# Kernel tuning notes

Measured on AMD Instinct MI355X. Metric: run time of the kernel, lower is better.

Reference implementation:

```python
"""Two-layer hybrid backbone for a diffusion / flow-matching generator over latent tokens.

The residual stream holds latent tokens x (BATCH, SEQ, D_MODEL) and context tokens ctx (BATCH, CTX_LEN, D_MODEL).
Both pass through the SAME layer weights. Latent tokens are modulated adaLN-style by SiLU(c) (c: (BATCH, D_MODEL));
context tokens by SiLU(c_ctx) (c_ctx: (D_MODEL,)) through the same per-layer linear map.
Even layers: one combined input projection feeding (A) multi-head latent attention (low-rank q / kv compression,
decoupled rotary key with 2-D axial rotary over the latent grid, QK-norm) and (B) a short gated depthwise
width-3 convolution; head-group outputs are concatenated into one output projection.
Odd layers: (C) Fourier token mixing: per channel group, real part of the orthonormal 2-D DFT over
(positions, group channels), followed by a linear map.
Every layer is followed by a dense SwiGLU FFN. Latent queries attend in one softmax to all latent keys plus all
context keys; context queries attend to context keys only; convolution and Fourier treat the two sequences separately.
Output: latent stream (BATCH, SEQ, D_MODEL).
"""
import jax, jax.numpy as jnp
from jax import lax

D_MODEL = 1024
BATCH = 2
SEQ = 8192
DEPTH = 2

GRID_W = 64
CTX_LEN = 256
N_EVEN = (DEPTH + 1) // 2
N_ODD = DEPTH // 2

MLA_HEADS = 8
QK_NOPE_DIM = 64
QK_ROPE_DIM = 32
QK_HEAD_DIM = QK_NOPE_DIM + QK_ROPE_DIM
V_HEAD_DIM = 64
Q_LORA_RANK = 384
KV_LORA_RANK = 256
QK_SCALE = QK_HEAD_DIM ** -0.5
ROPE_BASE = 10000.0
BLOCK_Q = 128
CONV_GROUPS = 8
CONV_GROUP_DIM = 64
CONV_DIM = CONV_GROUPS * CONV_GROUP_DIM
CONV_WIDTH = 3
CONV_OFFSET = Q_LORA_RANK + KV_LORA_RANK + QK_ROPE_DIM
IN_PROJ_DIM = CONV_OFFSET + 3 * CONV_DIM
MIX_OUT_DIM = MLA_HEADS * V_HEAD_DIM + CONV_DIM
FOURIER_GROUPS = 4
FOURIER_GROUP_DIM = D_MODEL // FOURIER_GROUPS
D_FF = ((8 * D_MODEL + 3 * 256 - 1) // (3 * 256)) * 256
EPS = 1e-6


def rmsnorm(x, g):
    xf = x.astype(jnp.float32)
    y = xf * lax.rsqrt(jnp.mean(xf * xf, axis=-1, keepdims=True) + EPS)
    return (y * g.astype(jnp.float32)).astype(x.dtype)


def axial_angles(T):
    rows = T // GRID_W
    row = jnp.broadcast_to(jnp.arange(rows)[:, None], (rows, GRID_W)).reshape(-1).astype(jnp.float32)
    col = jnp.broadcast_to(jnp.arange(GRID_W)[None, :], (rows, GRID_W)).reshape(-1).astype(jnp.float32)
    half = QK_ROPE_DIM // 2
    inv = 1.0 / (ROPE_BASE ** (jnp.arange(0, half, 2, dtype=jnp.float32) / half))
    return row[:, None] * inv, col[:, None] * inv


def rotate(x, ang):
    cos = jnp.cos(ang)[:, None, :].astype(x.dtype)
    sin = jnp.sin(ang)[:, None, :].astype(x.dtype)
    x1, x2 = jnp.split(x, 2, axis=-1)
    return jnp.concatenate([x1 * cos - x2 * sin, x2 * cos + x1 * sin], axis=-1)


def axial_rope(x, ang_row, ang_col):
    half = QK_ROPE_DIM // 2
    return jnp.concatenate([rotate(x[..., :half], ang_row), rotate(x[..., half:], ang_col)], axis=-1)


def mla_qkv(proj, q_norm_g, kv_norm_g, w_uq, w_ukv, q_gain, k_gain, angles):
    B, T, _ = proj.shape
    cq = proj[..., :Q_LORA_RANK]
    ckv = proj[..., Q_LORA_RANK:Q_LORA_RANK + KV_LORA_RANK]
    k_pe = proj[..., Q_LORA_RANK + KV_LORA_RANK:CONV_OFFSET]
    q = (rmsnorm(cq, q_norm_g) @ w_uq).reshape(B, T, MLA_HEADS, QK_HEAD_DIM)
    kv = (rmsnorm(ckv, kv_norm_g) @ w_ukv).reshape(B, T, MLA_HEADS, QK_NOPE_DIM + V_HEAD_DIM)
    k_nope, v = kv[..., :QK_NOPE_DIM], kv[..., QK_NOPE_DIM:]
    k = jnp.concatenate([k_nope, jnp.broadcast_to(k_pe[:, :, None, :], (B, T, MLA_HEADS, QK_ROPE_DIM))], axis=-1)
    q = rmsnorm(q, q_gain)
    k = rmsnorm(k, k_gain)
    if angles is not None:
        ang_row, ang_col = angles
        q = jnp.concatenate([q[..., :QK_NOPE_DIM], axial_rope(q[..., QK_NOPE_DIM:], ang_row, ang_col)], axis=-1)
        k = jnp.concatenate([k[..., :QK_NOPE_DIM], axial_rope(k[..., QK_NOPE_DIM:], ang_row, ang_col)], axis=-1)
    return q, k, v


def attend(q, k, v):
    s = jnp.einsum('bqhd,bkhd->bhqk', q, k, preferred_element_type=jnp.float32) * QK_SCALE
    p = jax.nn.softmax(s, axis=-1)
    return jnp.einsum('bhqk,bkhd->bqhd', p.astype(v.dtype), v)


def attend_blocked(q, k, v):
    B, S, H, D = q.shape
    nb = S // BLOCK_Q
    qb = q.reshape(B, nb, BLOCK_Q, H, D).transpose(1, 0, 2, 3, 4)
    ob = lax.map(lambda qi: attend(qi, k, v), qb)
    return ob.transpose(1, 0, 2, 3, 4).reshape(B, S, H * V_HEAD_DIM)


def short_conv(p, conv_w):
    b_gate, c_gate, u = jnp.split(p, 3, axis=-1)
    z = c_gate * u
    T = z.shape[1]
    zp = jnp.pad(z, ((0, 0), (1, 1), (0, 0)))
    y = zp[:, 0:T] * conv_w[0] + zp[:, 1:T + 1] * conv_w[1] + zp[:, 2:T + 2] * conv_w[2]
    return b_gate * y


def even_mixer(h_lat, h_ctx, w_in, q_norm_g, kv_norm_g, w_uq, w_ukv, q_gain, k_gain, conv_w, w_o, with_ctx_out):
    B, S, _ = h_lat.shape
    L = h_ctx.shape[1]
    p_lat = h_lat @ w_in
    p_ctx = h_ctx @ w_in
    q_l, k_l, v_l = mla_qkv(p_lat, q_norm_g, kv_norm_g, w_uq, w_ukv, q_gain, k_gain, axial_angles(S))
    q_c, k_c, v_c = mla_qkv(p_ctx, q_norm_g, kv_norm_g, w_uq, w_ukv, q_gain, k_gain, None)
    k_all = jnp.concatenate([k_l, k_c], axis=1)
    v_all = jnp.concatenate([v_l, v_c], axis=1)
    a_l = attend_blocked(q_l, k_all, v_all)
    s_l = short_conv(p_lat[..., CONV_OFFSET:], conv_w)
    out_l = jnp.concatenate([a_l, s_l], axis=-1) @ w_o
    if not with_ctx_out:
        return out_l, None
    a_c = attend(q_c, k_c, v_c).reshape(B, L, MLA_HEADS * V_HEAD_DIM)
    s_c = short_conv(p_ctx[..., CONV_OFFSET:], conv_w)
    out_c = jnp.concatenate([a_c, s_c], axis=-1) @ w_o
    return out_l, out_c


def fourier_mixer(h, w_f):
    B, T, _ = h.shape
    hg = h.astype(jnp.float32).reshape(B, T, FOURIER_GROUPS, FOURIER_GROUP_DIM)
    f = jnp.fft.fft2(hg, axes=(1, 3), norm="ortho").real
    return f.reshape(B, T, D_MODEL).astype(h.dtype) @ w_f


def swiglu(h, w1, w3, w2):
    return (jax.nn.silu(h @ w1) * (h @ w3)) @ w2


def ada(cvec, w, b):
    return jnp.split(jax.nn.silu(cvec) @ w + b, 6, axis=-1)


def setup_inputs(seed: int = 0) -> dict:
    key = jax.random.key(seed)
    ks = jax.random.split(key, 24)
    nrm = jax.random.normal
    f32 = jnp.float32
    D = D_MODEL
    return {
        "x": nrm(ks[0], (BATCH, SEQ, D), f32),
        "c": nrm(ks[1], (BATCH, D), f32),
        "ctx": nrm(ks[2], (BATCH, CTX_LEN, D), f32),
        "c_ctx": nrm(ks[3], (D,), f32),
        "ada_w": nrm(ks[4], (DEPTH, D, 6 * D), f32) * D ** -0.5,
        "ada_b": nrm(ks[5], (DEPTH, 6 * D), f32) * 0.01,
        "norm1_g": 1.0 + 0.02 * nrm(ks[6], (DEPTH, D), f32),
        "norm2_g": 1.0 + 0.02 * nrm(ks[7], (DEPTH, D), f32),
        "w_in": nrm(ks[8], (N_EVEN, D, IN_PROJ_DIM), f32) * D ** -0.5,
        "q_norm_g": 1.0 + 0.02 * nrm(ks[9], (N_EVEN, Q_LORA_RANK), f32),
        "kv_norm_g": 1.0 + 0.02 * nrm(ks[10], (N_EVEN, KV_LORA_RANK), f32),
        "w_uq": nrm(ks[11], (N_EVEN, Q_LORA_RANK, MLA_HEADS * QK_HEAD_DIM), f32) * Q_LORA_RANK ** -0.5,
        "w_ukv": nrm(ks[12], (N_EVEN, KV_LORA_RANK, MLA_HEADS * (QK_NOPE_DIM + V_HEAD_DIM)), f32) * KV_LORA_RANK ** -0.5,
        "q_gain": 1.0 + 0.02 * nrm(ks[13], (N_EVEN, QK_HEAD_DIM), f32),
        "k_gain": 1.0 + 0.02 * nrm(ks[14], (N_EVEN, QK_HEAD_DIM), f32),
        "conv_w": nrm(ks[15], (N_EVEN, CONV_WIDTH, CONV_DIM), f32) * CONV_WIDTH ** -0.5,
        "w_o": nrm(ks[16], (N_EVEN, MIX_OUT_DIM, D), f32) * MIX_OUT_DIM ** -0.5,
        "w_fourier": nrm(ks[17], (N_ODD, D, D), f32) * D ** -0.5,
        "ffn_w1": nrm(ks[18], (DEPTH, D, D_FF), f32) * D ** -0.5,
        "ffn_w3": nrm(ks[19], (DEPTH, D, D_FF), f32) * D ** -0.5,
        "ffn_w2": nrm(ks[20], (DEPTH, D_FF, D), f32) * D_FF ** -0.5,
    }


def reference(x, c, ctx, c_ctx, ada_w, ada_b, norm1_g, norm2_g, w_in, q_norm_g, kv_norm_g, w_uq, w_ukv,
              q_gain, k_gain, conv_w, w_o, w_fourier, ffn_w1, ffn_w3, ffn_w2):
    for i in range(DEPTH):
        last = i == DEPTH - 1
        j = i // 2
        sh1, sc1, g1, sh2, sc2, g2 = [m[:, None, :] for m in ada(c, ada_w[i], ada_b[i])]
        csh1, csc1, cg1, csh2, csc2, cg2 = ada(c_ctx, ada_w[i], ada_b[i])
        h_l = rmsnorm(x, norm1_g[i]) * (1 + sc1) + sh1
        if i % 2 == 0:
            h_c = rmsnorm(ctx, norm1_g[i]) * (1 + csc1) + csh1
            out_l, out_c = even_mixer(h_l, h_c, w_in[j], q_norm_g[j], kv_norm_g[j], w_uq[j], w_ukv[j],
                                      q_gain[j], k_gain[j], conv_w[j], w_o[j], not last)
        else:
            out_l = fourier_mixer(h_l, w_fourier[j])
            out_c = None
            if not last:
                h_c = rmsnorm(ctx, norm1_g[i]) * (1 + csc1) + csh1
                out_c = fourier_mixer(h_c, w_fourier[j])
        x = x + g1 * out_l
        x = x + g2 * swiglu(rmsnorm(x, norm2_g[i]) * (1 + sc2) + sh2, ffn_w1[i], ffn_w3[i], ffn_w2[i])
        if not last:
            ctx = ctx + cg1 * out_c
            ctx = ctx + cg2 * swiglu(rmsnorm(ctx, norm2_g[i]) * (1 + csc2) + csh2, ffn_w1[i], ffn_w3[i], ffn_w2[i])
    return x
```

## Files before the change

### kernel.hip

```cpp
#include <hip/hip_runtime.h>
#include <hip/hip_cooperative_groups.h>
#include <cstdio>
#include <cstdint>
namespace cg = cooperative_groups;
#ifndef PROBE_SYNC
#define PROBE_SYNC 1
#endif
#ifndef PROBE_ATTN
#define PROBE_ATTN 1
#endif
#ifndef PROBE_FFNUP
#define PROBE_FFNUP 1
#endif

#define LAS __attribute__((address_space(3)))
typedef unsigned short bf16_t;
typedef short bf16x8 __attribute__((ext_vector_type(8)));
typedef short s16x4 __attribute__((ext_vector_type(4)));
typedef float f32x4 __attribute__((ext_vector_type(4)));
typedef float f32x16 __attribute__((ext_vector_type(16)));
typedef unsigned u32x4 __attribute__((ext_vector_type(4)));
typedef unsigned u32x2 __attribute__((ext_vector_type(2)));

constexpr int DM = 1024, SEQ = 8192, ML = 16384, MC = 512, MT = ML + MC;
constexpr int NINP = 2304, NIN = 2208, QR = 384, KVR = 256, NH = 8, DQK = 96, DFF = 2816, NKEY = 8448;
constexpr float EPS = 1e-6f;
constexpr float QSC = 0.10206207261596575f * 1.4426950408889634f;

constexpr size_t MiB = 1u << 20;
constexpr size_t WS_MOD = 1 * MiB;
constexpr size_t WS_WIN = 2 * MiB;
constexpr size_t WS_WUQ = WS_WIN + (size_t)NINP * 1024 * 2;
constexpr size_t WS_WUKV = WS_WUQ + (size_t)768 * 384 * 2;
constexpr size_t WS_WO = WS_WUKV + (size_t)1024 * 256 * 2;
constexpr size_t WS_WF = WS_WO + 2 * MiB;
constexpr size_t WS_WC = WS_WF + 2 * MiB;
constexpr size_t WS_D256 = WS_WC + 4 * MiB;
constexpr size_t WS_W1D = WS_D256 + 262144;
constexpr size_t WS_W2D = WS_W1D + 131072;
constexpr size_t WS_W13 = WS_W2D + 65536;
constexpr size_t W13_BYTES = (size_t)2 * DFF * 1024 * 2;
constexpr size_t WS_W2 = WS_W13 + 2 * W13_BYTES;
constexpr size_t W2_BYTES = (size_t)1024 * DFF * 2;
constexpr size_t WS_WEND = WS_W2 + 2 * W2_BYTES;
static_assert(WS_WEND <= 56 * MiB, "weights");
constexpr size_t WS_A = 56 * MiB;
constexpr size_t WS_B = 89 * MiB;
constexpr size_t WS_Q = WS_B;
constexpr size_t WS_KV = WS_B + 24 * MiB;
constexpr size_t WS_C = 164 * MiB;
constexpr size_t WS_CQN = WS_C;
constexpr size_t WS_CKVN = WS_C + 12 * MiB + 512 * 1024;
constexpr size_t WS_KF = WS_C;
constexpr size_t WS_VT = WS_C + 25 * MiB;
constexpr size_t WS_KPE = 206 * MiB;
constexpr size_t WS_H = WS_B;
constexpr size_t WS_Z1 = WS_B;
constexpr size_t WS_G2 = WS_B + 64 * MiB;
constexpr size_t WS_END = 256 * MiB;

__device__ __forceinline__ unsigned f2bf(float f) { unsigned u = __builtin_bit_cast(unsigned, f); return (u + 0x7fffu + ((u >> 16) & 1u)) >> 16; }
__device__ __forceinline__ unsigned pk2(float lo, float hi) { return f2bf(lo) | (f2bf(hi) << 16); }
__device__ __forceinline__ float bflo(unsigned w) { return __builtin_bit_cast(float, w << 16); }
__device__ __forceinline__ float bfhi(unsigned w) { return __builtin_bit_cast(float, w & 0xffff0000u); }
__device__ __forceinline__ float bf1(bf16_t h) { return __builtin_bit_cast(float, (unsigned)h << 16); }
__device__ __forceinline__ unsigned cvt_pk_bf16(float lo, float hi) { unsigned r; asm volatile("v_cvt_pk_bf16_f32 %0, %1, %2" : "=v"(r) : "v"(lo), "v"(hi)); return r; }
__device__ __forceinline__ float wave_sum(float v) {
#pragma unroll
    for (int o = 1; o < 64; o <<= 1) v += __shfl_xor(v, o);
    return v;
}
__device__ __forceinline__ float sin_rev(float r) { return __builtin_amdgcn_sinf(r); }
__device__ __forceinline__ float cos_rev(float r) { return __builtin_amdgcn_cosf(r); }
__device__ __forceinline__ float silu_f(float x) { return x * __builtin_amdgcn_rcpf(1.0f + __builtin_amdgcn_exp2f(-1.4426950408889634f * x)); }
#define LDS_WAIT() asm volatile("s_waitcnt lgkmcnt(0)" ::: "memory")

namespace pg8 {
constexpr int BM = 256, BK = 64, HALF = 128, HTB = HALF * BK * 2, STAGE_BYTES = 8 * HTB, NXCD = 8, WGM = 8;
__host__ __device__ __forceinline__ int lds_byte(int r, int c) { const int st = (r >> 4) * 2 + (c >> 5), rr = r & 15, cc = c & 31, ob = rr * 64 + cc * 2; return st * 1024 + (ob ^ (((ob >> 9) & 1) << 5)); }
__host__ __device__ __forceinline__ void stage_rc(int b, int& R, int& C) { const int st = b / 1024, sb = b % 1024, swz = sb ^ (((sb >> 9) & 1) << 5); R = (st >> 1) * 16 + swz / 64; C = (st & 1) * 32 + (swz % 64) / 2; }
__host__ __device__ __forceinline__ int perm32(int rho) { const int n = rho >> 4, i = rho & 15; return 8 * (i >> 2) + 4 * n + (i & 3); }

__device__ __forceinline__ void glds16s(const char* sbase, unsigned voff, unsigned lds_dst) { unsigned keep;
    asm volatile("s_mov_b32 %0, m0\n\ts_mov_b32 m0, %3\n\ts_nop 0\n\tglobal_load_lds_dwordx4 %1, %2\n\ts_mov_b32 m0, %0" : "=&s"(keep) : "v"(voff), "s"(sbase), "s"(lds_dst) : "memory"); }
struct Unit { int pm, pn; };
struct StaticOrder {
    int nM, nN, nwg, G, c;
    __device__ void init(int M, int N, int G_, int c_) { nM = M / BM; nN = N / BM; nwg = nM * nN; G = G_; c = c_; }
    __device__ bool next(int i, Unit& u) const {
        const long L = (long)i * G + c; if (L >= nwg) return false;
        int wgid = (int)L; { const int q = nwg / NXCD, r = nwg % NXCD, xcd = wgid % NXCD, off = wgid / NXCD; wgid = (xcd < r ? xcd * (q + 1) : r * (q + 1) + (xcd - r) * q) + off; }
        const int nig = WGM * nN, gid = wgid / nig, fm = gid * WGM, gsz = (nM - fm) < WGM ? (nM - fm) : WGM;
        u.pm = fm + ((wgid % nig) % gsz); u.pn = (wgid % nig) / gsz; return true;
    }
};
struct ProbStd {
    const char* A; const char* B; int K; unsigned rsA, rsB; size_t hsA, hsB, tsA, tsB;
    __device__ __forceinline__ const char* a_base(const Unit& u) const { return A + (size_t)u.pm * tsA; }
    __device__ __forceinline__ const char* b_base(const Unit& u) const { return B + (size_t)u.pn * tsB; }
};
__device__ __forceinline__ ProbStd make_std(const void* A, int lda, const void* B, int ldb, int K) {
    ProbStd p; p.A = (const char*)A; p.B = (const char*)B; p.K = K; p.rsA = lda * 2; p.rsB = ldb * 2;
    p.hsA = (size_t)128 * lda * 2; p.hsB = (size_t)128 * ldb * 2; p.tsA = 2 * p.hsA; p.tsB = 2 * p.hsB; return p;
}

template <class Epi, class Prob, bool ALIGN_EPI>
__device__ __forceinline__ void gemm_phase(LAS unsigned char* lds, const Prob& P, const StaticOrder& S, const Epi& E) {
    int tid = threadIdx.x; asm volatile("" : "+v"(tid));
    const int wid = __builtin_amdgcn_readfirstlane(tid >> 6), lane = tid & 63, wr = wid >> 2, wc = wid & 3, fr = lane & 15, fq = lane >> 4;
    const int nt = P.K / BK;
    unsigned voffA[2], voffB[2];
#pragma unroll
    for (int i = 0; i < 2; ++i) { int R, C; stage_rc(tid * 16 + i * 8192, R, C); const int Rb = (R & ~31) + perm32(R & 31);
        voffA[i] = (unsigned)R * P.rsA + (unsigned)C * 2u; voffB[i] = (unsigned)Rb * P.rsB + (unsigned)C * 2u; }
    const size_t kstep = (size_t)(BK * 2);
    const size_t hstepA = P.hsA, hstepB = P.hsB;
    const unsigned ldsw = (unsigned)wid * 1024u;
    const unsigned lds0 = (unsigned)(size_t)lds;
    const int aoff = lds_byte(wr * 64 + fr, fq * 8), boff = lds_byte(wc * 32 + fr, fq * 8);
#define PG8_SA(b, h) (((b) * 2 + (h)) * HTB)
#define PG8_SB(b, h) ((4 + (b) * 2 + (h)) * HTB)
#define PG8_STAGE(bufoff, gbase, voff) do { _Pragma("unroll") for (int _i = 0; _i < 2; ++_i) \
        glds16s((gbase), (voff)[_i], lds0 + (unsigned)(bufoff) + ldsw + _i * 8192u); } while (0)
#define PG8_LDA(dst, b, h) do { _Pragma("unroll") for (int m = 0; m < 4; ++m) _Pragma("unroll") for (int k = 0; k < 2; ++k) dst[m][k] = *(const LAS bf16x8*)(lds + PG8_SA(b, h) + aoff + m * 2048 + k * 1024); } while (0)
#define PG8_LDB(dst, b, h) do { _Pragma("unroll") for (int n = 0; n < 2; ++n) _Pragma("unroll") for (int k = 0; k < 2; ++k) dst[n][k] = *(const LAS bf16x8*)(lds + PG8_SB(b, h) + boff + n * 2048 + k * 1024); } while (0)
#define PG8_MMA(ai, bj, At, Bt) do { __builtin_amdgcn_s_setprio(1); _Pragma("unroll") for (int m = 0; m < 4; ++m) _Pragma("unroll") for (int n = 0; n < 2; ++n) _Pragma("unroll") for (int k = 0; k < 2; ++k) \
        acc[ai][bj][m][n] = __builtin_amdgcn_mfma_f32_16x16x32_bf16(Bt[n][k], At[m][k], acc[ai][bj][m][n], 0, 0, 0); __builtin_amdgcn_s_setprio(0); } while (0)
#define PG8_WAIT_V(n) asm volatile("s_waitcnt vmcnt(" #n ")" ::: "memory")
#define PG8_WAIT_L(n) asm volatile("s_waitcnt lgkmcnt(" #n ")" ::: "memory")
#define PG8_BAR __builtin_amdgcn_s_barrier()
#define PG8_SCHED __builtin_amdgcn_sched_barrier(0)
    Unit cur, nxt; int ui = 0;
    if (!S.next(0, cur)) return;
    f32x4 acc[2][2][4][2];
#pragma unroll
    for (int a = 0; a < 2; ++a)
#pragma unroll
        for (int b = 0; b < 2; ++b)
#pragma unroll
            for (int m = 0; m < 4; ++m)
#pragma unroll
                for (int n = 0; n < 2; ++n) acc[a][b][m][n] = (f32x4){0.f, 0.f, 0.f, 0.f};
    bf16x8 At[4][2], B0[2][2], B1[2][2];
    const char* cA = P.a_base(cur); const char* cB = P.b_base(cur);
    PG8_STAGE(PG8_SB(0, 0), cB, voffB); PG8_STAGE(PG8_SB(0, 1), cB + hstepB, voffB); PG8_STAGE(PG8_SA(0, 0), cA, voffA); PG8_STAGE(PG8_SA(0, 1), cA + hstepA, voffA);
    if (wr == 1) PG8_BAR;
    PG8_WAIT_V(2); PG8_BAR;
    PG8_STAGE(PG8_SB(1, 0), cB + kstep, voffB); PG8_STAGE(PG8_SA(1, 0), cA + kstep, voffA); PG8_STAGE(PG8_SB(1, 1), cB + hstepB + kstep, voffB);
    PG8_WAIT_V(6); PG8_BAR;
    for (;;) {
        const bool has_next = S.next(ui + 1, nxt);
        const char* nA = has_next ? P.a_base(nxt) : cA; const char* nB = has_next ? P.b_base(nxt) : cB;
        for (int t = 0; t < nt; t += 2) {
            const bool last = (t == nt - 2);
            const char* a1 = cA + (size_t)(t + 1) * kstep;
            const char* a2 = last ? nA : cA + (size_t)(t + 2) * kstep; const char* b2 = last ? nB : cB + (size_t)(t + 2) * kstep;
            const char* a3 = a2 + kstep; const char* b3 = b2 + kstep;
            PG8_LDB(B0, 0, 0); PG8_LDB(B1, 0, 1); PG8_SCHED; PG8_LDA(At, 0, 0); PG8_STAGE(PG8_SA(1, 1), a1 + hstepA, voffA);
            PG8_WAIT_V(8); PG8_WAIT_L(0); PG8_BAR; PG8_MMA(0, 0, At, B0); PG8_MMA(0, 1, At, B1); PG8_BAR; PG8_SCHED;
            PG8_LDA(At, 0, 1); PG8_STAGE(PG8_SB(0, 0), b2, voffB); PG8_STAGE(PG8_SB(0, 1), b2 + hstepB, voffB); PG8_STAGE(PG8_SA(0, 0), a2, voffA);
            PG8_WAIT_V(8); PG8_WAIT_L(0); PG8_BAR; PG8_MMA(1, 0, At, B0); PG8_MMA(1, 1, At, B1); PG8_BAR; PG8_SCHED;
            PG8_LDB(B0, 1, 0); PG8_LDB(B1, 1, 1); PG8_SCHED; PG8_LDA(At, 1, 0); PG8_STAGE(PG8_SA(0, 1), a2 + hstepA, voffA);
            PG8_WAIT_V(8); PG8_WAIT_L(0); PG8_BAR; PG8_MMA(0, 0, At, B0); PG8_MMA(0, 1, At, B1); PG8_BAR; PG8_SCHED;
            PG8_LDA(At, 1, 1); PG8_STAGE(PG8_SB(1, 0), b3, voffB); PG8_STAGE(PG8_SB(1, 1), b3 + hstepB, voffB); PG8_STAGE(PG8_SA(1, 0), a3, voffA);
            PG8_WAIT_V(8); PG8_WAIT_L(0); PG8_BAR; PG8_MMA(1, 0, At, B0); PG8_MMA(1, 1, At, B1); PG8_BAR; PG8_SCHED;
        }
        if constexpr (ALIGN_EPI) { if (wr == 0) PG8_BAR; }
        { int fr_ = fr, fq_ = fq; asm volatile("" : "+v"(fr_), "+v"(fq_)); E(acc, cur, wr, wc, fr_, fq_); }
        if (!has_next) break;
#pragma unroll
        for (int a = 0; a < 2; ++a)
#pragma unroll
            for (int b = 0; b < 2; ++b)
#pragma unroll
                for (int m = 0; m < 4; ++m)
#pragma unroll
                    for (int n = 0; n < 2; ++n) acc[a][b][m][n] = (f32x4){0.f, 0.f, 0.f, 0.f};
        cur = nxt; cA = nA; cB = nB; ++ui;
        if constexpr (ALIGN_EPI) { if (wr == 1) PG8_BAR; }
    }
    PG8_WAIT_V(0);
    if constexpr (!ALIGN_EPI) { if (wr == 0) PG8_BAR; }
    PG8_BAR;
#undef PG8_SA
#undef PG8_SB
#undef PG8_STAGE
#undef PG8_LDA
#undef PG8_LDB
#undef PG8_MMA
#undef PG8_WAIT_V
#undef PG8_WAIT_L
#undef PG8_BAR
#undef PG8_SCHED
}

typedef f32x4 Acc[2][2][4][2];
struct EpiBf16 {
    bf16_t* O; int ldc;
    __device__ __forceinline__ void operator()(const Acc& acc, const Unit& u, int wr, int wc, int fr, int fq) const {
        const int row0 = u.pm * BM + wr * 64 + fr, col0 = u.pn * BM + wc * 32 + 8 * fq;
#pragma unroll
        for (int ai = 0; ai < 2; ++ai)
#pragma unroll
            for (int m = 0; m < 4; ++m) { bf16_t* rowp = O + (size_t)(row0 + ai * HALF + m * 16) * ldc + col0;
#pragma unroll
                for (int bj = 0; bj < 2; ++bj) { const f32x4 v0 = acc[ai][bj][m][0], v1 = acc[ai][bj][m][1];
                    u32x4 w; w.x = cvt_pk_bf16(v0[0], v0[1]); w.y = cvt_pk_bf16(v0[2], v0[3]); w.z = cvt_pk_bf16(v1[0], v1[1]); w.w = cvt_pk_bf16(v1[2], v1[3]);
                    *(u32x4*)(rowp + bj * HALF) = w; } }
    }
};
struct EpiResid {
    const float* res; float* out; const float* gate0; int gstride;
    __device__ __forceinline__ void operator()(const Acc& acc, const Unit& u, int wr, int wc, int fr, int fq) const {
        const int row0 = u.pm * BM + wr * 64 + fr, col0 = u.pn * BM + wc * 32 + 8 * fq;
        const float* gp = gate0 + (size_t)(u.pm >> 5) * gstride + col0;
        f32x4 g[2][2];
#pragma unroll
        for (int bj = 0; bj < 2; ++bj)
#pragma unroll
            for (int n = 0; n < 2; ++n) g[bj][n] = *(const f32x4*)(gp + bj * HALF + 4 * n);
#pragma unroll
        for (int ai = 0; ai < 2; ++ai)
#pragma unroll
            for (int m = 0; m < 4; ++m) { const size_t off = (size_t)(row0 + ai * HALF + m * 16) * 1024 + col0;
#pragma unroll
                for (int bj = 0; bj < 2; ++bj)
#pragma unroll
                    for (int n = 0; n < 2; ++n) { const f32x4 r = *(const f32x4*)(res + off + bj * HALF + 4 * n);
                        *(f32x4*)(out + off + bj * HALF + 4 * n) = r + g[bj][n] * acc[ai][bj][m][n]; } }
    }
};
struct EpiSwiglu {
    bf16_t* H;
    __device__ __forceinline__ void operator()(const Acc& acc, const Unit& u, int wr, int wc, int fr, int fq) const {
        const int row0 = u.pm * BM + wr * 64 + fr, col0 = u.pn * HALF + wc * 32 + 8 * fq;
#pragma unroll
        for (int ai = 0; ai < 2; ++ai)
#pragma unroll
            for (int m = 0; m < 4; ++m) { bf16_t* rowp = H + (size_t)(row0 + ai * HALF + m * 16) * DFF + col0;
                f32x4 h0, h1;
#pragma unroll
                for (int j = 0; j < 4; ++j) { h0[j] = silu_f(acc[ai][0][m][0][j]) * acc[ai][1][m][0][j]; h1[j] = silu_f(acc[ai][0][m][1][j]) * acc[ai][1][m][1][j]; }
                u32x4 w; w.x = cvt_pk_bf16(h0[0], h0[1]); w.y = cvt_pk_bf16(h0[2], h0[3]); w.z = cvt_pk_bf16(h1[0], h1[1]); w.w = cvt_pk_bf16(h1[2], h1[3]);
                *(u32x4*)rowp = w; }
    }
};
struct EpiG1 {
    bf16_t* Z1;
    __device__ __forceinline__ void operator()(const Acc& acc, const Unit& u, int wr, int wc, int fr, int fq) const {
        const unsigned b = u.pn >> 5, q = u.pn & 31, ns0 = wc * 32 + 8 * fq;
        const unsigned j0 = u.pm * BM + wr * 64 + fr;
        const unsigned cs = j0 >> 10;
        bf16_t* base = Z1 + ((size_t)(b * 1024u) * 64u * 256u + (size_t)(2u * q) * 256u + cs * 128u + ns0);
#pragma unroll
        for (int ai = 0; ai < 2; ++ai)
#pragma unroll
            for (int m = 0; m < 4; ++m) { const unsigned ch = (j0 + ai * HALF + m * 16) & 1023u; bf16_t* rp = base + (size_t)ch * (64u * 256u);
#pragma unroll
                for (int bj = 0; bj < 2; ++bj) { const f32x4 v0 = acc[ai][bj][m][0], v1 = acc[ai][bj][m][1];
                    u32x4 w; w.x = cvt_pk_bf16(v0[0], v0[1]); w.y = cvt_pk_bf16(v0[2], v0[3]); w.z = cvt_pk_bf16(v1[0], v1[1]); w.w = cvt_pk_bf16(v1[2], v1[3]);
                    *(u32x4*)(rp + bj * 256) = w; }
                asm volatile("" ::: "memory"); }
    }
};
struct EpiG2 {
    bf16_t* G2;
    __device__ __forceinline__ void operator()(const Acc& acc, const Unit& u, int wr, int wc, int fr, int fq) const {
        const unsigned rho00 = u.pn * BM + wc * 32 + 8 * fq;
#pragma unroll
        for (int m = 0; m < 4; ++m) { const unsigned ka = wr * 64 + m * 16 + fr; const float kaf = (float)ka * (1.0f / 8192.0f);
#pragma unroll
            for (int bj = 0; bj < 2; ++bj) { const unsigned rho0 = rho00 + bj * HALF, bc = rho0 >> 6, nf0 = rho0 & 63u;
                bf16_t* dp = G2 + ((size_t)(bc * 128u + ka) * 128u + nf0);
#pragma unroll
                for (int n = 0; n < 2; ++n) { const f32x4 gr = acc[0][bj][m][n], gi = acc[1][bj][m][n]; f32x4 o_r, o_i;
#pragma unroll
                    for (int j = 0; j < 4; ++j) { const float rev = (float)(nf0 + 4 * n + j) * kaf; const float c = cos_rev(rev), s = sin_rev(rev);
                        o_r[j] = gr[j] * c + gi[j] * s; o_i[j] = gi[j] * c - gr[j] * s; }
                    u32x2 wre, wim; wre.x = cvt_pk_bf16(o_r[0], o_r[1]); wre.y = cvt_pk_bf16(o_r[2], o_r[3]); wim.x = cvt_pk_bf16(o_i[0], o_i[1]); wim.y = cvt_pk_bf16(o_i[2], o_i[3]);
                    *(u32x2*)(dp + 4 * n) = wre; *(u32x2*)(dp + 64 + 4 * n) = wim;
                    asm volatile("" ::: "memory"); } } }
    }
};
struct EpiG3 {
    float* out; const float* gate0; int gstride;
    __device__ __forceinline__ void operator()(const Acc& acc, const Unit& u, int wr, int wc, int fr, int fq) const {
        if (wr != 0) return;
        const int chblk = u.pn & 3, ka = (u.pn >> 2) & 127, b = u.pn >> 9, ch0 = chblk * 256 + wc * 32 + 8 * fq;
        const float* gp = gate0 + (size_t)b * gstride + ch0;
#pragma unroll
        for (int m = 0; m < 4; ++m) { const int kb = m * 16 + fr; const size_t off = ((size_t)b * 8192 + ka + 128 * kb) * 1024 + ch0;
#pragma unroll
            for (int bj = 0; bj < 2; ++bj)
#pragma unroll
                for (int n = 0; n < 2; ++n) { const f32x4 g = *(const f32x4*)(gp + bj * HALF + 4 * n); const f32x4 r = *(const f32x4*)(out + off + bj * HALF + 4 * n);
                    *(f32x4*)(out + off + bj * HALF + 4 * n) = r + g * acc[0][bj][m][n]; } }
    }
};
struct ProbWc {
    const char* WfT; const char* D; int K; unsigned rsA, rsB; size_t hsA, hsB;
    __device__ __forceinline__ const char* a_base(const Unit& u) const { return WfT + ((size_t)(u.pm & 3) * 256 * 1024 + (size_t)u.pn * 256) * 2; }
    __device__ __forceinline__ const char* b_base(const Unit& u) const { return D + (size_t)(u.pm >> 2) * 256 * 256 * 2; }
};
struct ProbG1 {
    const char* WcT; const char* XN; int K; unsigned rsA, rsB; size_t hsA, hsB;
    __device__ __forceinline__ const char* a_base(const Unit& u) const { return WcT + (size_t)u.pm * 256 * 1024 * 2; }
    __device__ __forceinline__ const char* b_base(const Unit& u) const { return XN + ((size_t)(u.pn >> 5) * 8192 + 2 * (u.pn & 31)) * 2048; }
};
struct ProbG3 {
    const char* W2d; const char* G2; int K; unsigned rsA, rsB; size_t hsA, hsB;
    __device__ __forceinline__ const char* a_base(const Unit&) const { return W2d; }
    __device__ __forceinline__ const char* b_base(const Unit& u) const { const int chblk = u.pn & 3, ka = (u.pn >> 2) & 127, b = u.pn >> 9;
        return G2 + (((size_t)(b * 1024 + chblk * 256) * 128 + ka) * 128) * 2; }
};
}

#define RLX_AGENT __ATOMIC_RELAXED, __HIP_MEMORY_SCOPE_AGENT
#define XB_TMO      128
#define XB_XCNT(j)  (256  + 64 * (j))
#define XB_XSUB(j)  (1280 + 64 * (j))
#define XB_XGEN(j)  (2304 + 64 * (j))
#define XB_TOP      3328
#define XB_TOPGEN   3392
#define XCD_BAR_WORDS 3456
#define XB_SPIN_CAP (1u << 18)

__device__ __forceinline__ unsigned xb_ld(unsigned* p)              { return __hip_atomic_load(p, __ATOMIC_RELAXED, __HIP_MEMORY_SCOPE_AGENT); }
__device__ __forceinline__ unsigned xb_add(unsigned* p, unsigned v) { return __hip_atomic_fetch_add(p, v, __ATOMIC_RELAXED, __HIP_MEMORY_SCOPE_AGENT); }
__device__ __forceinline__ unsigned xb_xcc_id() { return (unsigned)__builtin_amdgcn_s_getreg((3 << 11) | 20) & 0xFu; }
#define XB_SPIN(cond, bar) do { unsigned _sp = 0; while (cond) { __builtin_amdgcn_s_sleep(1); \
    if ((++_sp & 255u) == 0u) { if (xb_ld(&(bar)[XB_TMO])) break; if (_sp > XB_SPIN_CAP) { atomicAdd(&(bar)[XB_TMO], 1u); break; } } } } while (0)

struct XcdBarrier {
    unsigned* bar; unsigned x;
    volatile LAS unsigned* st;
};

__device__ __forceinline__ XcdBarrier xcd_barrier_post(unsigned* bar, volatile LAS unsigned* st) {
    XcdBarrier b; b.bar = bar; b.x = xb_xcc_id(); b.st = st;
    if (threadIdx.x == 0) (void)xb_add(&bar[XB_XCNT(b.x)], 1u);
    return b;
}
__device__ __forceinline__ void xcd_barrier_complete(unsigned* bar, unsigned x, unsigned& nloc, unsigned& nx) {
    const unsigned G = gridDim.x * gridDim.y * gridDim.z;
    unsigned sum, cnt, mine, sp = 0u;
    for (;;) {
        sum = 0u; cnt = 0u; mine = 0u;
#pragma unroll
        for (unsigned j = 0; j < 16; ++j) { const unsigned c = xb_ld(&bar[XB_XCNT(j)]); sum += c; cnt += (c > 0u) ? 1u : 0u; mine = (j == x) ? c : mine; }
        if (sum == G) break;
        __builtin_amdgcn_s_sleep(1);
        if ((++sp & 255u) == 0u) { if (xb_ld(&bar[XB_TMO])) break; if (sp > XB_SPIN_CAP) { atomicAdd(&bar[XB_TMO], 1u); break; } }
    }
    nloc = mine > 0u ? mine : 1u; nx = cnt > 0u ? cnt : 1u;
}

__device__ __forceinline__ void xcd_barrier(const XcdBarrier& b) {
    asm volatile("s_waitcnt vmcnt(0)" ::: "memory");
    __syncthreads();
    if (threadIdx.x == 0) {
        unsigned* bar = b.bar;
        __builtin_amdgcn_s_waitcnt(0);
        unsigned nloc = b.st[0], nx = b.st[1];
        if (nloc == 0u) { xcd_barrier_complete(bar, b.x, nloc, nx); b.st[0] = nloc; b.st[1] = nx; }
        const unsigned old = xb_add(&bar[XB_XSUB(b.x)], 1u);
        const unsigned gen = old / nloc;
        if (old + 1u == (gen + 1u) * nloc) {
            __builtin_amdgcn_fence(__ATOMIC_RELEASE, "agent");
            asm volatile("s_waitcnt vmcnt(0)" ::: "memory");
            const unsigned og = xb_add(&bar[XB_TOP], 1u);
            const unsigned tg = og / nx;
            if (og + 1u == (tg + 1u) * nx) xb_add(&bar[XB_TOPGEN], 1u);
            else XB_SPIN(xb_ld(&bar[XB_TOPGEN]) == tg, bar);
            __builtin_amdgcn_fence(__ATOMIC_ACQUIRE, "agent");
            xb_add(&bar[XB_XGEN(b.x)], 1u);
            asm volatile("s_waitcnt vmcnt(0)" ::: "memory");
        } else {
            XB_SPIN(xb_ld(&bar[XB_XGEN(b.x)]) == gen, bar);
            __builtin_amdgcn_fence(__ATOMIC_ACQUIRE, "agent");
            asm volatile("s_waitcnt vmcnt(0)" ::: "memory");
        }
    }
    __syncthreads();
}
struct Args {
    const float* in[21]; float* out; unsigned char* ws;
};
constexpr int NWAVES = 8, NTHR = 512;
constexpr int LDS_BYTES = 147456;

__device__ __forceinline__ void ada_item(const Args& a, int item, LAS unsigned char* lds, int tid, int lane, int wave) {
    const int layer = item / 96, n0 = (item % 96) * 64;
    LAS float* sil = (LAS float*)lds; LAS float* red = sil + 3072;
    const float* c = a.in[1]; const float* cc = a.in[3];
    for (int i = tid; i < 3072; i += NTHR) { const int v = i >> 10, k = i & 1023; const float cv = (v < 2) ? c[v * 1024 + k] : cc[k]; sil[i] = cv / (1.0f + __expf(-cv)); }
    __syncthreads();
    const float* W = a.in[4] + (size_t)layer * 1024 * 6144 + n0 + lane;
    float a0 = 0.f, a1 = 0.f, a2 = 0.f; const int k0 = wave * 128;
#pragma unroll 8
    for (int kk = 0; kk < 128; ++kk) { const int k = k0 + kk; const float w = W[(size_t)k * 6144]; a0 += sil[k] * w; a1 += sil[1024 + k] * w; a2 += sil[2048 + k] * w; }
    red[(wave * 3 + 0) * 64 + lane] = a0; red[(wave * 3 + 1) * 64 + lane] = a1; red[(wave * 3 + 2) * 64 + lane] = a2;
    __syncthreads();
    if (tid < 192) { const int v = tid >> 6, l = tid & 63; float s = a.in[5][layer * 6144 + n0 + l];
#pragma unroll
        for (int w = 0; w < 8; ++w) s += red[(w * 3 + v) * 64 + l];
        ((float*)(a.ws + WS_MOD))[(layer * 3 + v) * 6144 + n0 + l] = s; }
    __syncthreads();
}
__device__ __forceinline__ void transpose_item(const float* W, int N, bf16_t* WT, int ldk, int k0, int n0, int drow0, LAS float* scr, int lane) {
#pragma unroll 8
    for (int i = 0; i < 32; ++i) { const int kk = 2 * i + (lane >> 5); scr[kk * 33 + (lane & 31)] = W[(size_t)(k0 + kk) * N + n0 + (lane & 31)]; }
    LDS_WAIT(); asm volatile("" ::: "memory");
    const int c = lane & 7;
#pragma unroll
    for (int j = 0; j < 4; ++j) { const int n = (lane >> 3) + 8 * j; const LAS float* s = scr + (8 * c) * 33 + n;
        u32x4 o; o.x = pk2(s[0 * 33], s[1 * 33]); o.y = pk2(s[2 * 33], s[3 * 33]); o.z = pk2(s[4 * 33], s[5 * 33]); o.w = pk2(s[6 * 33], s[7 * 33]);
        *(u32x4*)(WT + (size_t)(drow0 + n) * ldk + k0 + 8 * c) = o; }
    LDS_WAIT(); asm volatile("" ::: "memory");
}
__device__ __forceinline__ void p0_prologue(const Args& a, LAS unsigned char* lds, int tid, int lane, int wave) {
    asm volatile("" : "+v"(lane), "+v"(tid));
    unsigned char* ws = a.ws;
    if (blockIdx.x < 192) ada_item(a, blockIdx.x, lds, tid, lane, wave);
    LAS float* scr = (LAS float*)(lds + wave * 16384);
    const int gw = blockIdx.x * NWAVES + wave, NGW = gridDim.x * NWAVES;
    constexpr int I_IN = 16 * 69, I_UQ = 6 * 24, I_UKV = 4 * 32, I_O = 512, I_F = 512, I_13 = 16 * 88, I_2 = 44 * 32;
    constexpr int NITEMS = I_IN + I_UQ + I_UKV + I_O + I_F + 2 * (2 * I_13 + I_2);
    for (int it = gw; it < NITEMS; it += NGW) {
        int r = it;
        if (r < I_IN) { const int kb = r / 69, nb = r % 69; transpose_item(a.in[8], NIN, (bf16_t*)(ws + WS_WIN), 1024, 64 * kb, 32 * nb, 32 * nb, scr, lane); continue; } r -= I_IN;
        if (r < I_UQ) { const int kb = r / 24, nb = r % 24; transpose_item(a.in[11], 768, (bf16_t*)(ws + WS_WUQ), 384, 64 * kb, 32 * nb, 32 * nb, scr, lane); continue; } r -= I_UQ;
        if (r < I_UKV) { const int kb = r / 32, nb = r % 32; transpose_item(a.in[12], 1024, (bf16_t*)(ws + WS_WUKV), 256, 64 * kb, 32 * nb, 32 * nb, scr, lane); continue; } r -= I_UKV;
        if (r < I_O) { const int kb = r / 32, nb = r % 32; transpose_item(a.in[16], 1024, (bf16_t*)(ws + WS_WO), 1024, 64 * kb, 32 * nb, 32 * nb, scr, lane); continue; } r -= I_O;
        if (r < I_F) { const int kb = r / 32, nb = r % 32; transpose_item(a.in[17], 1024, (bf16_t*)(ws + WS_WF), 1024, 64 * kb, 32 * nb, 32 * nb, scr, lane); continue; } r -= I_F;
        const int layer = r / (2 * I_13 + I_2); r -= layer * (2 * I_13 + I_2);
        if (r < 2 * I_13) { const int s = r / I_13; r -= s * I_13; const int kb = r / 88, nb = r % 88, n0 = 32 * nb;
            transpose_item(a.in[s ? 19 : 18] + (size_t)layer * 1024 * DFF, DFF, (bf16_t*)(ws + WS_W13 + layer * W13_BYTES), 1024, 64 * kb, n0, 256 * (n0 >> 7) + 128 * s + (n0 & 127), scr, lane); continue; }
        r -= 2 * I_13;
        { const int kb = r / 32, nb = r % 32; transpose_item(a.in[20] + (size_t)layer * DFF * 1024, 1024, (bf16_t*)(ws + WS_W2 + layer * W2_BYTES), DFF, 64 * kb, 32 * nb, 32 * nb, scr, lane); }
    }
    const int gt = blockIdx.x * NTHR + tid, NGT = gridDim.x * NTHR;
    { unsigned* z = (unsigned*)(ws + WS_WIN + (size_t)NIN * 1024 * 2); for (int i = gt; i < 96 * 1024 / 2; i += NGT) z[i] = 0u; }
    { bf16_t* d = (bf16_t*)(ws + WS_D256);
      for (int i = gt; i < 131072; i += NGT) { const int cs = i >> 16, c = (i >> 8) & 255, cp = i & 255; const float rev = (float)((c * cp) & 255) * (1.0f / 256.0f);
          const float v = cs ? -sin_rev(rev) : cos_rev(rev); d[i] = (bf16_t)f2bf(v * 0.0625f); } }
    { bf16_t* d = (bf16_t*)(ws + WS_W1D);
      for (int i = gt; i < 65536; i += NGT) { const int row = i >> 8, col = i & 255, ro = row >> 7, ka = row & 127, ri = col >> 7, n = col & 127; const float rev = (float)((n * ka) & 127) * (1.0f / 128.0f);
          const float c = cos_rev(rev), s = sin_rev(rev); const float v = (ro == 0) ? (ri == 0 ? c : s) : (ri == 0 ? -s : c); d[i] = (bf16_t)f2bf(v * 0.08838834764831845f); } }
    { bf16_t* d = (bf16_t*)(ws + WS_W2D);
      for (int i = gt; i < 32768; i += NGT) { const int row = i >> 7, col = i & 127, ri = col >> 6, n2 = col & 63; float v = 0.f;
          if (row < 64) { const float rev = (float)((n2 * row) & 63) * (1.0f / 64.0f); v = (ri == 0 ? cos_rev(rev) : sin_rev(rev)) * 0.125f; }
          d[i] = (bf16_t)f2bf(v); } }
}

__device__ __forceinline__ void norm_row(const float* xrow, bf16_t* orow, const float* g, const float* sc, const float* sh, int lane) {
    const f32x4* xr = (const f32x4*)xrow + lane;
    f32x4 v[4]; float s = 0.f;
#pragma unroll
    for (int j = 0; j < 4; ++j) { v[j] = xr[64 * j]; s += (v[j].x * v[j].x + v[j].y * v[j].y) + (v[j].z * v[j].z + v[j].w * v[j].w); }
    const float rstd = rsqrtf(wave_sum(s) * (1.0f / 1024.0f) + EPS);
    u32x2* o8 = (u32x2*)orow + lane;
#pragma unroll
    for (int j = 0; j < 4; ++j) { const f32x4 gg = ((const f32x4*)g)[64 * j + lane], cc = ((const f32x4*)sc)[64 * j + lane], hh = ((const f32x4*)sh)[64 * j + lane];
        const f32x4 y = v[j] * rstd * gg * (cc + 1.0f) + hh; u32x2 w; w.x = pk2(y.x, y.y); w.y = pk2(y.z, y.w); o8[64 * j] = w; }
}
__device__ __forceinline__ void norm_pass(const float* src, int nrows, bf16_t* dst, const float* g, const float* mod, int sh_chunk, int vfixed, int lane, int wave) {
    asm volatile("" : "+v"(lane));
    const int gw = blockIdx.x * NWAVES + wave, NGW = gridDim.x * NWAVES;
    for (int r = gw; r < nrows; r += NGW) { const int v = vfixed >= 0 ? vfixed : (r >> 13); const float* mv = mod + v * 6144 + sh_chunk * 1024;
        norm_row(src + (size_t)r * 1024, dst + (size_t)r * 1024, g, mv + 1024, mv, lane); }
}

__device__ __forceinline__ float sumsq8(u32x4 c) { float s = 0.f;
#pragma unroll
    for (int i = 0; i < 4; ++i) { const float a = bflo(c[i]), b = bfhi(c[i]); s += a * a + b * b; } return s; }
__device__ __forceinline__ u32x4 scale8(u32x4 c, float r, const float* g) { const f32x4 g0 = *(const f32x4*)g, g1 = *(const f32x4*)(g + 4); u32x4 o;
    o.x = pk2(bflo(c.x) * r * g0.x, bfhi(c.x) * r * g0.y); o.y = pk2(bflo(c.y) * r * g0.z, bfhi(c.y) * r * g0.w);
    o.z = pk2(bflo(c.z) * r * g1.x, bfhi(c.z) * r * g1.y); o.w = pk2(bflo(c.w) * r * g1.z, bfhi(c.w) * r * g1.w); return o; }
__device__ __forceinline__ void prep1_pass(const Args& a, int lane, int wave) {
    asm volatile("" : "+v"(lane));
    unsigned char* ws = a.ws;
    const bf16_t* P = (const bf16_t*)(ws + WS_B); bf16_t* CQN = (bf16_t*)(ws + WS_CQN); bf16_t* CKVN = (bf16_t*)(ws + WS_CKVN); bf16_t* KPE = (bf16_t*)(ws + WS_KPE); bf16_t* MIX = (bf16_t*)(ws + WS_A);
    const float* qg = a.in[9]; const float* kvg = a.in[10]; const float* cw = a.in[15];
    f32x4 w0[2], w1[2], w2[2];
#pragma unroll
    for (int i = 0; i < 2; ++i) { w0[i] = *(const f32x4*)(cw + 8 * lane + 4 * i); w1[i] = *(const f32x4*)(cw + 512 + 8 * lane + 4 * i); w2[i] = *(const f32x4*)(cw + 1024 + 8 * lane + 4 * i); }
    const int gw = blockIdx.x * NWAVES + wave, NGW = gridDim.x * NWAVES;
    for (int r = gw; r < MT; r += NGW) {
        const bf16_t* pr = P + (size_t)r * NINP;
        const u32x4 c1 = *(const u32x4*)(pr + lane * 8);
        u32x4 c2 = (u32x4){0u, 0u, 0u, 0u}; if (lane < 20) c2 = *(const u32x4*)(pr + 512 + lane * 8);
        const float ss1 = sumsq8(c1), ss2 = sumsq8(c2);
        const float sq = wave_sum(lane < 48 ? ss1 : 0.f);
        const float skv = wave_sum((lane >= 48 ? ss1 : 0.f) + (lane < 16 ? ss2 : 0.f));
        const float rq = rsqrtf(sq * (1.0f / 384.0f) + EPS), rkv = rsqrtf(skv * (1.0f / 256.0f) + EPS);
        if (lane < 48) *(u32x4*)(CQN + (size_t)r * QR + 8 * lane) = scale8(c1, rq, qg + 8 * lane);
        else *(u32x4*)(CKVN + (size_t)r * KVR + 8 * (lane - 48)) = scale8(c1, rkv, kvg + 8 * (lane - 48));
        if (lane < 16) *(u32x4*)(CKVN + (size_t)r * KVR + 128 + 8 * lane) = scale8(c2, rkv, kvg + 128 + 8 * lane);
        else if (lane < 20) *(u32x4*)(KPE + (size_t)r * 32 + 8 * (lane - 16)) = c2;
        if (r < ML) {
            const int t = r & (SEQ - 1);
            const bf16_t* cb = pr + 672 + 8 * lane;
            const u32x4 bg = *(const u32x4*)cb, cg0 = *(const u32x4*)(cb + 512), u0 = *(const u32x4*)(cb + 1024);
            u32x4 cgm = (u32x4){0u, 0u, 0u, 0u}, um = cgm, cgp = cgm, up = cgm;
            if (t > 0) { cgm = *(const u32x4*)(cb - NINP + 512); um = *(const u32x4*)(cb - NINP + 1024); }
            if (t < SEQ - 1) { cgp = *(const u32x4*)(cb + NINP + 512); up = *(const u32x4*)(cb + NINP + 1024); }
            u32x4 o;
#pragma unroll
            for (int i = 0; i < 4; ++i) {
                const float zl_m = bflo(cgm[i]) * bflo(um[i]), zh_m = bfhi(cgm[i]) * bfhi(um[i]);
                const float zl_0 = bflo(cg0[i]) * bflo(u0[i]), zh_0 = bfhi(cg0[i]) * bfhi(u0[i]);
                const float zl_p = bflo(cgp[i]) * bflo(up[i]), zh_p = bfhi(cgp[i]) * bfhi(up[i]);
                const int e = 2 * i;
                const float yl = zl_m * w0[e >> 2][e & 3] + zl_0 * w1[e >> 2][e & 3] + zl_p * w2[e >> 2][e & 3];
                const float yh = zh_m * w0[(e + 1) >> 2][(e + 1) & 3] + zh_0 * w1[(e + 1) >> 2][(e + 1) & 3] + zh_p * w2[(e + 1) >> 2][(e + 1) & 3];
                o[i] = pk2(bflo(bg[i]) * yl, bfhi(bg[i]) * yh);
            }
            *(u32x4*)(MIX + (size_t)r * 1024 + 512 + 8 * lane) = o;
        }
    }
}

__device__ __forceinline__ void prep2_pass(const Args& a, LAS unsigned char* lds, int tid, int lane, int wave) {
    asm volatile("" : "+v"(lane), "+v"(tid));
    unsigned char* ws = a.ws;
    bf16_t* Q = (bf16_t*)(ws + WS_Q); const bf16_t* KV = (const bf16_t*)(ws + WS_KV); const bf16_t* KPE = (const bf16_t*)(ws + WS_KPE);
    bf16_t* Kf = (bf16_t*)(ws + WS_KF); bf16_t* Vt = (bf16_t*)(ws + WS_VT);
    const float* qgain = a.in[13]; const float* kgain = a.in[14];
    const int head = lane >> 3, sub = lane & 7;
    const float inv = __builtin_amdgcn_exp2f(-(float)sub * 1.6609640474436813f) * 0.15915494309189535f;
    float qgn[8], kgn[8], qgp[4], kgp[4];
#pragma unroll
    for (int e = 0; e < 8; ++e) { qgn[e] = qgain[8 * sub + e] * QSC; kgn[e] = kgain[8 * sub + e]; }
#pragma unroll
    for (int i = 0; i < 4; ++i) { qgp[i] = qgain[64 + sub + 8 * i] * QSC; kgp[i] = kgain[64 + sub + 8 * i]; }
    for (int blk = blockIdx.x; blk < MT / 64; blk += gridDim.x) {
        const int r0 = blk * 64; const bool latent = blk < 256;
        const int b = latent ? (blk >> 7) : ((blk - 256) >> 2);
        const int key0 = latent ? ((blk & 127) * 64) : (SEQ + ((blk - 256) & 3) * 64);
#pragma unroll
        for (int i = 0; i < 8; ++i) { const int id = tid + 512 * i, row = id >> 6, cc = id & 63, h = cc >> 3, part = cc & 7;
            const u32x4 v = *(const u32x4*)(KV + (size_t)(r0 + row) * 1024 + h * 128 + 64 + part * 8);
            *(LAS u32x4*)(lds + row * 1024 + cc * 16) = v; }
        for (int i = 0; i < 8; ++i) {
            const int r = r0 + 8 * wave + i, kl = 8 * wave + i;
            float cr = 1.f, sr = 0.f, ccol = 1.f, scol = 0.f;
            if (latent) { const int t = r & (SEQ - 1); const float ar = (float)(t >> 6) * inv, ac = (float)(t & 63) * inv;
                cr = cos_rev(ar - floorf(ar)); sr = sin_rev(ar - floorf(ar)); ccol = cos_rev(ac - floorf(ac)); scol = sin_rev(ac - floorf(ac)); }
            const bf16_t* kpe = KPE + (size_t)r * 32;
            if (latent) {
                bf16_t* qp = Q + (size_t)r * 768 + head * 96;
                const u32x4 nv = *(const u32x4*)(qp + 8 * sub);
                float pe[4];
#pragma unroll
                for (int j = 0; j < 4; ++j) pe[j] = bf1(qp[64 + sub + 8 * j]);
                float ss = sumsq8(nv) + (pe[0] * pe[0] + pe[1] * pe[1]) + (pe[2] * pe[2] + pe[3] * pe[3]);
                ss += __shfl_xor(ss, 1); ss += __shfl_xor(ss, 2); ss += __shfl_xor(ss, 4);
                const float rs = rsqrtf(ss * (1.0f / 96.0f) + EPS);
                u32x4 o; o.x = pk2(bflo(nv.x) * rs * qgn[0], bfhi(nv.x) * rs * qgn[1]); o.y = pk2(bflo(nv.y) * rs * qgn[2], bfhi(nv.y) * rs * qgn[3]);
                o.z = pk2(bflo(nv.z) * rs * qgn[4], bfhi(nv.z) * rs * qgn[5]); o.w = pk2(bflo(nv.w) * rs * qgn[6], bfhi(nv.w) * rs * qgn[7]);
                *(u32x4*)(qp + 8 * sub) = o;
                const float p0 = pe[0] * rs * qgp[0], p1 = pe[1] * rs * qgp[1], p2 = pe[2] * rs * qgp[2], p3 = pe[3] * rs * qgp[3];
                qp[64 + sub] = (bf16_t)f2bf(p0 * cr - p1 * sr); qp[72 + sub] = (bf16_t)f2bf(p1 * cr + p0 * sr);
                qp[80 + sub] = (bf16_t)f2bf(p2 * ccol - p3 * scol); qp[88 + sub] = (bf16_t)f2bf(p3 * ccol + p2 * scol);
            }
            {
                const u32x4 nv = *(const u32x4*)(KV + (size_t)r * 1024 + head * 128 + 8 * sub);
                float pe[4];
#pragma unroll
                for (int j = 0; j < 4; ++j) pe[j] = bf1(kpe[sub + 8 * j]);
                float ss = sumsq8(nv) + (pe[0] * pe[0] + pe[1] * pe[1]) + (pe[2] * pe[2] + pe[3] * pe[3]);
                ss += __shfl_xor(ss, 1); ss += __shfl_xor(ss, 2); ss += __shfl_xor(ss, 4);
                const float rs = rsqrtf(ss * (1.0f / 96.0f) + EPS);
                bf16_t* kp = Kf + ((size_t)(b * NH + head) * NKEY + key0 + kl) * DQK;
                u32x4 o; o.x = pk2(bflo(nv.x) * rs * kgn[0], bfhi(nv.x) * rs * kgn[1]); o.y = pk2(bflo(nv.y) * rs * kgn[2], bfhi(nv.y) * rs * kgn[3]);
                o.z = pk2(bflo(nv.z) * rs * kgn[4], bfhi(nv.z) * rs * kgn[5]); o.w = pk2(bflo(nv.w) * rs * kgn[6], bfhi(nv.w) * rs * kgn[7]);
                *(u32x4*)(kp + 8 * sub) = o;
                const float p0 = pe[0] * rs * kgp[0], p1 = pe[1] * rs * kgp[1], p2 = pe[2] * rs * kgp[2], p3 = pe[3] * rs * kgp[3];
                kp[64 + sub] = (bf16_t)f2bf(p0 * cr - p1 * sr); kp[72 + sub] = (bf16_t)f2bf(p1 * cr + p0 * sr);
                kp[80 + sub] = (bf16_t)f2bf(p2 * ccol - p3 * scol); kp[88 + sub] = (bf16_t)f2bf(p3 * ccol + p2 * scol);
            }
        }
        __syncthreads();
        { const int h = tid >> 6, d = tid & 63; bf16_t* vp = Vt + ((size_t)(b * NH + h) * 64 + d) * NKEY + key0;
#pragma unroll
          for (int i = 0; i < 8; ++i) { unsigned short e[8];
#pragma unroll
              for (int k = 0; k < 8; ++k) e[k] = *(const LAS unsigned short*)(lds + (8 * i + k) * 1024 + tid * 2);
              u32x4 o; o.x = e[0] | ((unsigned)e[1] << 16); o.y = e[2] | ((unsigned)e[3] << 16); o.z = e[4] | ((unsigned)e[5] << 16); o.w = e[6] | ((unsigned)e[7] << 16);
              *(u32x4*)(vp + 8 * i) = o; } }
        __syncthreads();
    }
}

__device__ __forceinline__ void attn_phase(const Args& a, LAS unsigned char* lds, int tid, int lane, int wid) {
    asm volatile("" : "+v"(lane), "+v"(tid));
    unsigned char* ws = a.ws;
    const bf16_t* Q = (const bf16_t*)(ws + WS_Q); const bf16_t* Kf = (const bf16_t*)(ws + WS_KF); const bf16_t* Vt = (const bf16_t*)(ws + WS_VT); bf16_t* MIX = (bf16_t*)(ws + WS_A);
    constexpr int BUF = 22528, VOFF = 13312, NT = NKEY / 64;
    const int q = lane & 31, hi = lane >> 5;
    const int xcd = blockIdx.x & 7, l = blockIdx.x >> 3;
    const int kkey0 = tid / 12, kpart0 = tid % 12, kkey1 = (512 + tid) / 12, kpart1 = (512 + tid) % 12;
    const int vd = tid >> 3, vpart = tid & 7;
    for (int it = 0; it < 2; ++it) {
        const int bh = 2 * xcd + it, b = bh >> 3, h = bh & 7, qb = l;
        const size_t qrow = (size_t)b * SEQ + qb * 256 + wid * 32 + q;
        bf16x8 qf[6];
#pragma unroll
        for (int d0 = 0; d0 < 6; ++d0) qf[d0] = *(const bf16x8*)(Q + qrow * 768 + h * 96 + d0 * 16 + hi * 8);
        const bf16_t* Kh = Kf + (size_t)bh * NKEY * DQK; const bf16_t* Vh = Vt + (size_t)bh * 64 * NKEY;
        u32x4 kr0, kr1 = (u32x4){0u, 0u, 0u, 0u}, vr;
        kr0 = *(const u32x4*)(Kh + tid * 8); if (tid < 256) kr1 = *(const u32x4*)(Kh + (512 + tid) * 8);
        vr = *(const u32x4*)(Vh + (size_t)vd * NKEY + vpart * 8);
        *(LAS u32x4*)(lds + kkey0 * 208 + kpart0 * 16) = kr0; if (tid < 256) *(LAS u32x4*)(lds + kkey1 * 208 + kpart1 * 16) = kr1;
        *(LAS u32x2*)(lds + VOFF + vd * 136 + vpart * 16) = (u32x2){vr.x, vr.y}; *(LAS u32x2*)(lds + VOFF + vd * 136 + vpart * 16 + 8) = (u32x2){vr.z, vr.w};
        __syncthreads();
        float m = -1e30f, lsum = 0.f; f32x16 o0 = {}, o1 = {};
        for (int t = 0; t < NT; ++t) {
            const bool more = (t + 1 < NT);
            if (more) { const bf16_t* kt = Kh + (size_t)(t + 1) * 64 * DQK; kr0 = *(const u32x4*)(kt + tid * 8); if (tid < 256) kr1 = *(const u32x4*)(kt + (512 + tid) * 8);
                vr = *(const u32x4*)(Vh + (size_t)vd * NKEY + (t + 1) * 64 + vpart * 8); }
            LAS unsigned char* kb = lds + (t & 1) * BUF;
            f32x16 p0 = {}, p1 = {};
#pragma unroll
            for (int d0 = 0; d0 < 6; ++d0) {
                const bf16x8 a0 = *(const LAS bf16x8*)(kb + q * 208 + d0 * 32 + hi * 16);
                const bf16x8 a1 = *(const LAS bf16x8*)(kb + (32 + q) * 208 + d0 * 32 + hi * 16);
                p0 = __builtin_amdgcn_mfma_f32_32x32x16_bf16(a0, qf[d0], p0, 0, 0, 0);
                p1 = __builtin_amdgcn_mfma_f32_32x32x16_bf16(a1, qf[d0], p1, 0, 0, 0);
            }
            float mx = fmaxf(p0[0], p1[0]);
#pragma unroll
            for (int r = 1; r < 16; ++r) mx = fmaxf(mx, fmaxf(p0[r], p1[r]));
            mx = fmaxf(mx, __shfl_xor(mx, 32));
            const float mn = fmaxf(m, mx), alpha = __builtin_amdgcn_exp2f(m - mn); m = mn;
            float rs = 0.f;
#pragma unroll
            for (int r = 0; r < 16; ++r) { p0[r] = __builtin_amdgcn_exp2f(p0[r] - mn); p1[r] = __builtin_amdgcn_exp2f(p1[r] - mn); rs += p0[r] + p1[r]; }
            lsum = lsum * alpha + rs;
#pragma unroll
            for (int r = 0; r < 16; ++r) { o0[r] *= alpha; o1[r] *= alpha; }
#pragma unroll
            for (int s = 0; s < 4; ++s) {
                u32x4 pw;
                if (s == 0) { pw.x = cvt_pk_bf16(p0[0], p0[1]); pw.y = cvt_pk_bf16(p0[2], p0[3]); pw.z = cvt_pk_bf16(p0[4], p0[5]); pw.w = cvt_pk_bf16(p0[6], p0[7]); }
                else if (s == 1) { pw.x = cvt_pk_bf16(p0[8], p0[9]); pw.y = cvt_pk_bf16(p0[10], p0[11]); pw.z = cvt_pk_bf16(p0[12], p0[13]); pw.w = cvt_pk_bf16(p0[14], p0[15]); }
                else if (s == 2) { pw.x = cvt_pk_bf16(p1[0], p1[1]); pw.y = cvt_pk_bf16(p1[2], p1[3]); pw.z = cvt_pk_bf16(p1[4], p1[5]); pw.w = cvt_pk_bf16(p1[6], p1[7]); }
                else { pw.x = cvt_pk_bf16(p1[8], p1[9]); pw.y = cvt_pk_bf16(p1[10], p1[11]); pw.z = cvt_pk_bf16(p1[12], p1[13]); pw.w = cvt_pk_bf16(p1[14], p1[15]); }
                const bf16x8 pb = __builtin_bit_cast(bf16x8, pw);
                const LAS unsigned char* vb = kb + VOFF + q * 136 + (16 * s + 4 * hi) * 2;
                const s16x4 l0 = *(const LAS s16x4*)(vb), h0 = *(const LAS s16x4*)(vb + 16);
                const s16x4 l1 = *(const LAS s16x4*)(vb + 32 * 136), h1 = *(const LAS s16x4*)(vb + 32 * 136 + 16);
                const bf16x8 va0 = (bf16x8){l0[0], l0[1], l0[2], l0[3], h0[0], h0[1], h0[2], h0[3]};
                const bf16x8 va1 = (bf16x8){l1[0], l1[1], l1[2], l1[3], h1[0], h1[1], h1[2], h1[3]};
                o0 = __builtin_amdgcn_mfma_f32_32x32x16_bf16(va0, pb, o0, 0, 0, 0);
                o1 = __builtin_amdgcn_mfma_f32_32x32x16_bf16(va1, pb, o1, 0, 0, 0);
            }
            if (more) { LAS unsigned char* nb = lds + ((t + 1) & 1) * BUF;
                *(LAS u32x4*)(nb + kkey0 * 208 + kpart0 * 16) = kr0; if (tid < 256) *(LAS u32x4*)(nb + kkey1 * 208 + kpart1 * 16) = kr1;
                *(LAS u32x2*)(nb + VOFF + vd * 136 + vpart * 16) = (u32x2){vr.x, vr.y}; *(LAS u32x2*)(nb + VOFF + vd * 136 + vpart * 16 + 8) = (u32x2){vr.z, vr.w}; }
            __syncthreads();
        }
        const float lt = lsum + __shfl_xor(lsum, 32); const float il = 1.0f / lt;
        bf16_t* op = MIX + qrow * 1024 + h * 64 + 4 * hi;
#pragma unroll
        for (int g = 0; g < 4; ++g) {
            u32x2 w0, w1; w0.x = cvt_pk_bf16(o0[4 * g] * il, o0[4 * g + 1] * il); w0.y = cvt_pk_bf16(o0[4 * g + 2] * il, o0[4 * g + 3] * il);
            w1.x = cvt_pk_bf16(o1[4 * g] * il, o1[4 * g + 1] * il); w1.y = cvt_pk_bf16(o1[4 * g + 2] * il, o1[4 * g + 3] * il);
            *(u32x2*)(op + 8 * g) = w0; *(u32x2*)(op + 32 + 8 * g) = w1;
        }
    }
}

__global__ void __launch_bounds__(NTHR, 2) fwd_kernel(Args a) {
    extern __shared__ __attribute__((aligned(16))) unsigned char lds_raw[];
    LAS unsigned char* lds = (LAS unsigned char*)lds_raw;
    cg::grid_group grid = cg::this_grid();
    unsigned* barw = (unsigned*)a.ws;
    volatile LAS unsigned* bst = (volatile LAS unsigned*)(lds_raw + 131072 + 64);
    if (threadIdx.x < 2) bst[threadIdx.x] = 0u;
    if (blockIdx.x == 0) for (int i = threadIdx.x; i < XCD_BAR_WORDS; i += NTHR) barw[i] = 0u;
    __syncthreads();
    XcdBarrier xbar; xbar.bar = barw; xbar.x = 0; xbar.st = bst;
#define GSYNC() do { for (int s_ = 0; s_ < PROBE_SYNC; ++s_) xcd_barrier(xbar); } while (0)
    const int tid = threadIdx.x, lane = tid & 63, wave = __builtin_amdgcn_readfirstlane(tid >> 6);
    const int G = gridDim.x, cu = blockIdx.x;
    unsigned char* ws = a.ws;
    const float* mod = (const float*)(ws + WS_MOD);
    bf16_t* XN = (bf16_t*)(ws + WS_A);

    p0_prologue(a, lds, tid, lane, wave);
    grid.sync();
    xbar = xcd_barrier_post(barw, bst);
    norm_pass(a.in[0], ML, XN, a.in[6], mod, 0, -1, lane, wave);
    norm_pass(a.in[2], MC, XN + (size_t)ML * 1024, a.in[6], mod, 0, 2, lane, wave);
    GSYNC();
    { pg8::ProbStd p = pg8::make_std(XN, 1024, ws + WS_WIN, 1024, 1024); pg8::StaticOrder S; S.init(MT, NINP, G, cu);
      pg8::EpiBf16 E{(bf16_t*)(ws + WS_B), NINP}; pg8::gemm_phase<pg8::EpiBf16, pg8::ProbStd, true>(lds, p, S, E); }
    { pg8::ProbWc p{(const char*)(ws + WS_WF), (const char*)(ws + WS_D256), 256, 1024 * 2, 256 * 2, (size_t)128 * 1024 * 2, (size_t)128 * 256 * 2};
      pg8::StaticOrder S; S.init(2048, 1024, G, (cu + 32) & 255);
      pg8::EpiBf16 E{(bf16_t*)(ws + WS_WC), 1024}; pg8::gemm_phase<pg8::EpiBf16, pg8::ProbWc, true>(lds, p, S, E); }
    GSYNC();
    prep1_pass(a, lane, wave);
    GSYNC();
    { pg8::ProbStd p = pg8::make_std(ws + WS_CQN, QR, ws + WS_WUQ, QR, QR); pg8::StaticOrder S; S.init(ML, 768, G, cu);
      pg8::EpiBf16 E{(bf16_t*)(ws + WS_Q), 768}; pg8::gemm_phase<pg8::EpiBf16, pg8::ProbStd, true>(lds, p, S, E); }
    { pg8::ProbStd p = pg8::make_std(ws + WS_CKVN, KVR, ws + WS_WUKV, KVR, KVR); pg8::StaticOrder S; S.init(MT, 1024, G, (cu + 64) & 255);
      pg8::EpiBf16 E{(bf16_t*)(ws + WS_KV), 1024}; pg8::gemm_phase<pg8::EpiBf16, pg8::ProbStd, true>(lds, p, S, E); }
    GSYNC();
    prep2_pass(a, lds, tid, lane, wave);
    GSYNC();
    for (int p_ = 0; p_ < PROBE_ATTN; ++p_) attn_phase(a, lds, tid, lane, wave);
    GSYNC();
    { pg8::ProbStd p = pg8::make_std(ws + WS_A, 1024, ws + WS_WO, 1024, 1024); pg8::StaticOrder S; S.init(ML, 1024, G, cu);
      pg8::EpiResid E{a.in[0], a.out, mod + 2 * 1024, 6144}; pg8::gemm_phase<pg8::EpiResid, pg8::ProbStd, true>(lds, p, S, E); }
    GSYNC();
#pragma unroll
    for (int layer = 0; layer < 2; ++layer) {
        const float* modl = mod + layer * 3 * 6144;
        if (layer == 1) {
            norm_pass(a.out, ML, XN, a.in[6] + 1024, modl, 0, -1, lane, wave);
            GSYNC();
            { pg8::ProbG1 p{(const char*)(ws + WS_WC), (const char*)XN, 1024, 1024 * 2, 64 * 2048, (size_t)128 * 1024 * 2, (size_t)2048};
              pg8::StaticOrder S; S.init(2048, 16384, G, cu);
              pg8::EpiG1 E{(bf16_t*)(ws + WS_Z1)}; pg8::gemm_phase<pg8::EpiG1, pg8::ProbG1, true>(lds, p, S, E); }
            GSYNC();
            { pg8::ProbStd p = pg8::make_std(ws + WS_W1D, 256, ws + WS_Z1, 256, 256); pg8::StaticOrder S; S.init(256, 131072, G, cu);
              pg8::EpiG2 E{(bf16_t*)(ws + WS_G2)}; pg8::gemm_phase<pg8::EpiG2, pg8::ProbStd, true>(lds, p, S, E); }
            GSYNC();
            { pg8::ProbG3 p{(const char*)(ws + WS_W2D), (const char*)(ws + WS_G2), 128, 128 * 2, 128 * 128 * 2, (size_t)128 * 128 * 2, (size_t)128 * 128 * 128 * 2};
              pg8::StaticOrder S; S.init(256, 262144, G, cu);
              pg8::EpiG3 E{a.out, modl + 2 * 1024, 6144}; pg8::gemm_phase<pg8::EpiG3, pg8::ProbG3, true>(lds, p, S, E); }
            GSYNC();
        }
        norm_pass(a.out, ML, XN, a.in[7] + layer * 1024, modl, 3, -1, lane, wave);
        GSYNC();
        { pg8::ProbStd p = pg8::make_std(XN, 1024, ws + WS_W13 + layer * W13_BYTES, 1024, 1024); pg8::StaticOrder S; S.init(ML, 2 * DFF, G, cu);
          pg8::EpiSwiglu E{(bf16_t*)(ws + WS_H)}; for (int p_ = 0; p_ < PROBE_FFNUP; ++p_) pg8::gemm_phase<pg8::EpiSwiglu, pg8::ProbStd, true>(lds, p, S, E); }
        GSYNC();
        { pg8::ProbStd p = pg8::make_std(ws + WS_H, DFF, ws + WS_W2 + layer * W2_BYTES, DFF, DFF); pg8::StaticOrder S; S.init(ML, 1024, G, cu);
          pg8::EpiResid E{a.out, a.out, modl + 5 * 1024, 6144}; pg8::gemm_phase<pg8::EpiResid, pg8::ProbStd, true>(lds, p, S, E); }
        if (layer == 0) GSYNC();
    }
}

extern "C" void kernel_launch(void* const* d_in, const int* in_sizes, int n_in, void* d_out, int out_size, void* d_ws, size_t ws_size, hipStream_t stream) {
    static int grid = 0;
    if (grid == 0) {
        if (n_in != 21 || out_size != ML * DM || ws_size < WS_END) { fprintf(stderr, "kernel_launch: unexpected problem (n_in %d out %d ws %zu)\n", n_in, out_size, ws_size); grid = -1; return; }
        int dev = 0, cus = 0, per_cu = 0;
        (void)hipGetDevice(&dev);
        (void)hipDeviceGetAttribute(&cus, hipDeviceAttributeMultiprocessorCount, dev);
        (void)hipFuncSetAttribute((const void*)fwd_kernel, hipFuncAttributeMaxDynamicSharedMemorySize, LDS_BYTES);
        (void)hipOccupancyMaxActiveBlocksPerMultiprocessor(&per_cu, (const void*)fwd_kernel, NTHR, LDS_BYTES);
        (void)hipGetLastError();
        grid = 256;
        if (cus < 256 || per_cu < 1) fprintf(stderr, "kernel_launch: cus %d per_cu %d\n", cus, per_cu);
    }
    if (grid < 0) return;
    Args a{};
    for (int i = 0; i < 21; ++i) a.in[i] = (const float*)d_in[i];
    a.out = (float*)d_out; a.ws = (unsigned char*)d_ws;
    void* args[] = {&a};
    hipError_t e = hipLaunchCooperativeKernel((const void*)fwd_kernel, dim3(grid), dim3(NTHR), args, LDS_BYTES, stream);
    if (e != hipSuccess) fprintf(stderr, "cooperative launch failed: %s\n", hipGetErrorString(e));
}
```

Measured before the change: 1.537 ms.

## Pipeline attention with async LDS DMA and lazy rescale; keep residual in bf16

The attention loop is rebuilt around a 4-slot ring of direct global-to-LDS DMA loads for K and V with swizzled layouts. QK^T for the next tile is interleaved with exp2 of the current tile under sched barriers, and the online-softmax rescale only runs when the row max grows past a threshold. Separately, the intermediate residual stream between layers is stored in bf16 instead of fp32, cutting traffic in the residual epilogues and the norm passes. The bf16 residual lowers precision of the hidden state, and the lazy-rescale threshold assumes scores stay bounded.

```diff
diff --git a/kernel.hip b/kernel.hip
--- a/kernel.hip
+++ b/kernel.hip
@@ -21,6 +21,7 @@
 typedef float f32x16 __attribute__((ext_vector_type(16)));
 typedef unsigned u32x4 __attribute__((ext_vector_type(4)));
 typedef unsigned u32x2 __attribute__((ext_vector_type(2)));
+typedef float f32x2 __attribute__((ext_vector_type(2)));
 
 constexpr int DM = 1024, SEQ = 8192, ML = 16384, MC = 512, MT = ML + MC;
 constexpr int NINP = 2304, NIN = 2208, QR = 384, KVR = 256, NH = 8, DQK = 96, DFF = 2816, NKEY = 8448;
@@ -57,6 +58,7 @@
 constexpr size_t WS_H = WS_B;
 constexpr size_t WS_Z1 = WS_B;
 constexpr size_t WS_G2 = WS_B + 64 * MiB;
+constexpr size_t WS_XB = 218 * MiB;
 constexpr size_t WS_END = 256 * MiB;
 
 __device__ __forceinline__ unsigned f2bf(float f) { unsigned u = __builtin_bit_cast(unsigned, f); return (u + 0x7fffu + ((u >> 16) & 1u)) >> 16; }
@@ -209,8 +211,12 @@
                     *(u32x4*)(rowp + bj * HALF) = w; } }
     }
 };
-struct EpiResid {
-    const float* res; float* out; const float* gate0; int gstride;
+__device__ __forceinline__ void ld8(const float* p, f32x4& a, f32x4& b) { a = *(const f32x4*)p; b = *(const f32x4*)(p + 4); }
+__device__ __forceinline__ void ld8(const bf16_t* p, f32x4& a, f32x4& b) { const u32x4 w = *(const u32x4*)p; a = (f32x4){bflo(w.x), bfhi(w.x), bflo(w.y), bfhi(w.y)}; b = (f32x4){bflo(w.z), bfhi(w.z), bflo(w.w), bfhi(w.w)}; }
+__device__ __forceinline__ void st8(float* p, const f32x4& a, const f32x4& b) { *(f32x4*)p = a; *(f32x4*)(p + 4) = b; }
+__device__ __forceinline__ void st8(bf16_t* p, const f32x4& a, const f32x4& b) { u32x4 w; w.x = cvt_pk_bf16(a[0], a[1]); w.y = cvt_pk_bf16(a[2], a[3]); w.z = cvt_pk_bf16(b[0], b[1]); w.w = cvt_pk_bf16(b[2], b[3]); *(u32x4*)p = w; }
+template <class TR, class TO> struct EpiResid {
+    const TR* res; TO* out; const float* gate0; int gstride;
     __device__ __forceinline__ void operator()(const Acc& acc, const Unit& u, int wr, int wc, int fr, int fq) const {
         const int row0 = u.pm * BM + wr * 64 + fr, col0 = u.pn * BM + wc * 32 + 8 * fq;
         const float* gp = gate0 + (size_t)(u.pm >> 5) * gstride + col0;
@@ -224,10 +230,8 @@
 #pragma unroll
             for (int m = 0; m < 4; ++m) { const size_t off = (size_t)(row0 + ai * HALF + m * 16) * 1024 + col0;
 #pragma unroll
-                for (int bj = 0; bj < 2; ++bj)
-#pragma unroll
-                    for (int n = 0; n < 2; ++n) { const f32x4 r = *(const f32x4*)(res + off + bj * HALF + 4 * n);
-                        *(f32x4*)(out + off + bj * HALF + 4 * n) = r + g[bj][n] * acc[ai][bj][m][n]; } }
+                for (int bj = 0; bj < 2; ++bj) { f32x4 r0, r1; ld8(res + off + bj * HALF, r0, r1);
+                    st8(out + off + bj * HALF, r0 + g[bj][0] * acc[ai][bj][m][0], r1 + g[bj][1] * acc[ai][bj][m][1]); } }
     }
 };
 struct EpiSwiglu {
@@ -283,7 +287,7 @@
     }
 };
 struct EpiG3 {
-    float* out; const float* gate0; int gstride;
+    bf16_t* out; const float* gate0; int gstride;
     __device__ __forceinline__ void operator()(const Acc& acc, const Unit& u, int wr, int wc, int fr, int fq) const {
         if (wr != 0) return;
         const int chblk = u.pn & 3, ka = (u.pn >> 2) & 127, b = u.pn >> 9, ch0 = chblk * 256 + wc * 32 + 8 * fq;
@@ -291,10 +295,8 @@
 #pragma unroll
         for (int m = 0; m < 4; ++m) { const int kb = m * 16 + fr; const size_t off = ((size_t)b * 8192 + ka + 128 * kb) * 1024 + ch0;
 #pragma unroll
-            for (int bj = 0; bj < 2; ++bj)
-#pragma unroll
-                for (int n = 0; n < 2; ++n) { const f32x4 g = *(const f32x4*)(gp + bj * HALF + 4 * n); const f32x4 r = *(const f32x4*)(out + off + bj * HALF + 4 * n);
-                    *(f32x4*)(out + off + bj * HALF + 4 * n) = r + g * acc[0][bj][m][n]; } }
+            for (int bj = 0; bj < 2; ++bj) { const f32x4 g0 = *(const f32x4*)(gp + bj * HALF), g1 = *(const f32x4*)(gp + bj * HALF + 4); f32x4 r0, r1; ld8(out + off + bj * HALF, r0, r1);
+                st8(out + off + bj * HALF, r0 + g0 * acc[0][bj][m][0], r1 + g1 * acc[0][bj][m][1]); } }
     }
 };
 struct ProbWc {
@@ -471,6 +473,24 @@
         norm_row(src + (size_t)r * 1024, dst + (size_t)r * 1024, g, mv + 1024, mv, lane); }
 }
 
+__device__ __forceinline__ void norm_row_b(const bf16_t* xrow, bf16_t* orow, const float* g, const float* sc, const float* sh, int lane) {
+    f32x4 v[4]; pg8::ld8(xrow + lane * 8, v[0], v[1]); pg8::ld8(xrow + 512 + lane * 8, v[2], v[3]); float s = 0.f;
+#pragma unroll
+    for (int j = 0; j < 4; ++j) s += (v[j].x * v[j].x + v[j].y * v[j].y) + (v[j].z * v[j].z + v[j].w * v[j].w);
+    const float rstd = rsqrtf(wave_sum(s) * (1.0f / 1024.0f) + EPS);
+#pragma unroll
+    for (int hh = 0; hh < 2; ++hh) { const int c = hh * 512 + lane * 8; f32x4 y[2];
+#pragma unroll
+        for (int k = 0; k < 2; ++k) { const f32x4 gg = *(const f32x4*)(g + c + 4 * k), cc = *(const f32x4*)(sc + c + 4 * k), h4 = *(const f32x4*)(sh + c + 4 * k); y[k] = v[2 * hh + k] * rstd * gg * (cc + 1.0f) + h4; }
+        pg8::st8(orow + c, y[0], y[1]); }
+}
+__device__ __forceinline__ void norm_pass_b(const bf16_t* src, int nrows, bf16_t* dst, const float* g, const float* mod, int sh_chunk, int lane, int wave) {
+    asm volatile("" : "+v"(lane));
+    const int gw = blockIdx.x * NWAVES + wave, NGW = gridDim.x * NWAVES;
+    for (int r = gw; r < nrows; r += NGW) { const float* mv = mod + (r >> 13) * 6144 + sh_chunk * 1024;
+        norm_row_b(src + (size_t)r * 1024, dst + (size_t)r * 1024, g, mv + 1024, mv, lane); }
+}
+
 __device__ __forceinline__ float sumsq8(u32x4 c) { float s = 0.f;
 #pragma unroll
     for (int i = 0; i < 4; ++i) { const float a = bflo(c[i]), b = bfhi(c[i]); s += a * a + b * b; } return s; }
@@ -593,74 +613,112 @@
     }
 }
 
+__device__ __forceinline__ float attn_rowmax(const f32x16& p0, const f32x16& p1) {
+    float a = __builtin_fmaxf(__builtin_fmaxf(p0[0], p0[1]), p1[0]), b = __builtin_fmaxf(__builtin_fmaxf(p0[2], p0[3]), p1[1]);
+    a = __builtin_fmaxf(__builtin_fmaxf(a, p1[2]), p1[3]);
+#pragma unroll
+    for (int r = 4; r < 16; r += 4) { a = __builtin_fmaxf(__builtin_fmaxf(a, p0[r]), p0[r + 1]); b = __builtin_fmaxf(__builtin_fmaxf(b, p0[r + 2]), p0[r + 3]);
+        a = __builtin_fmaxf(__builtin_fmaxf(a, p1[r]), p1[r + 1]); b = __builtin_fmaxf(__builtin_fmaxf(b, p1[r + 2]), p1[r + 3]); }
+    const float mx = __builtin_fmaxf(a, b);
+    auto rr = __builtin_amdgcn_permlane32_swap(__float_as_uint(mx), __float_as_uint(mx), false, false);
+    return __builtin_fmaxf(__uint_as_float(rr[0]), __uint_as_float(rr[1]));
+}
 __device__ __forceinline__ void attn_phase(const Args& a, LAS unsigned char* lds, int tid, int lane, int wid) {
     asm volatile("" : "+v"(lane), "+v"(tid));
     unsigned char* ws = a.ws;
-    const bf16_t* Q = (const bf16_t*)(ws + WS_Q); const bf16_t* Kf = (const bf16_t*)(ws + WS_KF); const bf16_t* Vt = (const bf16_t*)(ws + WS_VT); bf16_t* MIX = (bf16_t*)(ws + WS_A);
-    constexpr int BUF = 22528, VOFF = 13312, NT = NKEY / 64;
+    const bf16_t* Q = (const bf16_t*)(ws + WS_Q); const char* Kf = (const char*)(ws + WS_KF); const char* Vt = (const char*)(ws + WS_VT); bf16_t* MIX = (bf16_t*)(ws + WS_A);
+    constexpr int NS = 4, KSLOT = 13312, VBASE = NS * KSLOT, VSLOT = 8192, NT = NKEY / 64;
+    constexpr float THR = 8.0f;
     const int q = lane & 31, hi = lane >> 5;
     const int xcd = blockIdx.x & 7, l = blockIdx.x >> 3;
-    const int kkey0 = tid / 12, kpart0 = tid % 12, kkey1 = (512 + tid) / 12, kpart1 = (512 + tid) % 12;
-    const int vd = tid >> 3, vpart = tid & 7;
+    const unsigned lds0 = (unsigned)(size_t)lds;
+    unsigned koff[2];
+#pragma unroll
+    for (int i = 0; i < 2; ++i) { const int p = 64 * (wid + 8 * i) + lane, row = p / 13, c = p % 13, r31 = row & 31;
+        const int key = (row & 32) + ((r31 & 19) | ((r31 & 4) << 1) | ((r31 & 8) >> 1)); koff[i] = (unsigned)(key * 192 + (c < 12 ? c : 11) * 16); }
+    const bool k2 = wid < 5;
+    unsigned voffv; { const int d = 8 * wid + (lane >> 3), cp = lane & 7, c = cp ^ ((d >> 1) & 7); voffv = (unsigned)(d * (NKEY * 2) + c * 16); }
+    const unsigned kdst0 = lds0 + (unsigned)wid * 1024u, kdst1 = lds0 + (unsigned)(wid + 8) * 1024u, vdst = lds0 + VBASE + (unsigned)wid * 1024u;
+    const int kro = q * 208 + hi * 16;
+    int vro[4];
+#pragma unroll
+    for (int s = 0; s < 4; ++s) vro[s] = VBASE + q * 128 + (((2 * s + hi) ^ ((q >> 1) & 7)) * 16);
+#define DMA_K(tile, slot) do { const char* kb_ = Kh + (size_t)(tile) * (64 * 192); pg8::glds16s(kb_, koff[0], kdst0 + (slot) * KSLOT); if (k2) pg8::glds16s(kb_, koff[1], kdst1 + (slot) * KSLOT); } while (0)
+#define DMA_V(tile, slot) pg8::glds16s(Vh + (size_t)(tile) * 128, voffv, vdst + (slot) * VSLOT)
+#define SBAR() __builtin_amdgcn_sched_barrier(0)
+#define EXP2(P, R) do { P[R] = __builtin_amdgcn_exp2f(P[R]); P[R + 1] = __builtin_amdgcn_exp2f(P[R + 1]); rs2 += (f32x2){P[R], P[R + 1]}; } while (0)
+#define PKP(P, B) __builtin_bit_cast(bf16x8, (u32x4){cvt_pk_bf16(P[B], P[B + 1]), cvt_pk_bf16(P[B + 2], P[B + 3]), cvt_pk_bf16(P[B + 4], P[B + 5]), cvt_pk_bf16(P[B + 6], P[B + 7])})
     for (int it = 0; it < 2; ++it) {
         const int bh = 2 * xcd + it, b = bh >> 3, h = bh & 7, qb = l;
         const size_t qrow = (size_t)b * SEQ + qb * 256 + wid * 32 + q;
+        const char* Kh = Kf + (size_t)bh * NKEY * 192; const char* Vh = Vt + (size_t)bh * 64 * NKEY * 2;
+        DMA_K(0, 0); DMA_K(1, 1); DMA_V(0, 0); DMA_K(2, 2); DMA_V(1, 1); DMA_K(3, 3); DMA_V(2, 2);
         bf16x8 qf[6];
 #pragma unroll
         for (int d0 = 0; d0 < 6; ++d0) qf[d0] = *(const bf16x8*)(Q + qrow * 768 + h * 96 + d0 * 16 + hi * 8);
-        const bf16_t* Kh = Kf + (size_t)bh * NKEY * DQK; const bf16_t* Vh = Vt + (size_t)bh * 64 * NKEY;
-        u32x4 kr0, kr1 = (u32x4){0u, 0u, 0u, 0u}, vr;
-        kr0 = *(const u32x4*)(Kh + tid * 8); if (tid < 256) kr1 = *(const u32x4*)(Kh + (512 + tid) * 8);
-        vr = *(const u32x4*)(Vh + (size_t)vd * NKEY + vpart * 8);
-        *(LAS u32x4*)(lds + kkey0 * 208 + kpart0 * 16) = kr0; if (tid < 256) *(LAS u32x4*)(lds + kkey1 * 208 + kpart1 * 16) = kr1;
-        *(LAS u32x2*)(lds + VOFF + vd * 136 + vpart * 16) = (u32x2){vr.x, vr.y}; *(LAS u32x2*)(lds + VOFF + vd * 136 + vpart * 16 + 8) = (u32x2){vr.z, vr.w};
-        __syncthreads();
-        float m = -1e30f, lsum = 0.f; f32x16 o0 = {}, o1 = {};
+        asm volatile("s_waitcnt vmcnt(0) lgkmcnt(0)\n\ts_barrier" ::: "memory");
+        f32x16 pc0 = {}, pc1 = {};
+#pragma unroll
+        for (int d0 = 0; d0 < 6; ++d0) {
+            const bf16x8 a0 = *(const LAS bf16x8*)(lds + kro + d0 * 32), a1 = *(const LAS bf16x8*)(lds + kro + 32 * 208 + d0 * 32);
+            pc0 = __builtin_amdgcn_mfma_f32_32x32x16_bf16(a0, qf[d0], pc0, 0, 0, 0); pc1 = __builtin_amdgcn_mfma_f32_32x32x16_bf16(a1, qf[d0], pc1, 0, 0, 0);
+        }
+        float m = attn_rowmax(pc0, pc1), lsum = 0.f;
+#pragma unroll
+        for (int r = 0; r < 16; ++r) { pc0[r] -= m; pc1[r] -= m; }
+        f32x16 o0 = {}, o1 = {};
+        f32x2 rs2 = (f32x2){0.f, 0.f};
+        asm volatile("s_waitcnt lgkmcnt(0)\n\ts_barrier" ::: "memory");
         for (int t = 0; t < NT; ++t) {
-            const bool more = (t + 1 < NT);
-            if (more) { const bf16_t* kt = Kh + (size_t)(t + 1) * 64 * DQK; kr0 = *(const u32x4*)(kt + tid * 8); if (tid < 256) kr1 = *(const u32x4*)(kt + (512 + tid) * 8);
-                vr = *(const u32x4*)(Vh + (size_t)vd * NKEY + (t + 1) * 64 + vpart * 8); }
-            LAS unsigned char* kb = lds + (t & 1) * BUF;
-            f32x16 p0 = {}, p1 = {};
-#pragma unroll
-            for (int d0 = 0; d0 < 6; ++d0) {
-                const bf16x8 a0 = *(const LAS bf16x8*)(kb + q * 208 + d0 * 32 + hi * 16);
-                const bf16x8 a1 = *(const LAS bf16x8*)(kb + (32 + q) * 208 + d0 * 32 + hi * 16);
-                p0 = __builtin_amdgcn_mfma_f32_32x32x16_bf16(a0, qf[d0], p0, 0, 0, 0);
-                p1 = __builtin_amdgcn_mfma_f32_32x32x16_bf16(a1, qf[d0], p1, 0, 0, 0);
+            { const int tk = (t + 4 < NT) ? t + 4 : NT - 1, tv = (t + 3 < NT) ? t + 3 : NT - 1; DMA_K(tk, t & 3); DMA_V(tv, (t + 3) & 3); }
+            const float mx = attn_rowmax(pc0, pc1);
+            if (__builtin_expect(__any(mx > THR), 0)) {
+                const float dl = __builtin_fmaxf(mx, 0.f); m += dl; const float al = __builtin_amdgcn_exp2f(-dl); lsum *= al; rs2 *= al;
+#pragma unroll
+                for (int r = 0; r < 16; ++r) { pc0[r] -= dl; pc1[r] -= dl; o0[r] *= al; o1[r] *= al; }
             }
-            float mx = fmaxf(p0[0], p1[0]);
-#pragma unroll
-            for (int r = 1; r < 16; ++r) mx = fmaxf(mx, fmaxf(p0[r], p1[r]));
-            mx = fmaxf(mx, __shfl_xor(mx, 32));
-            const float mn = fmaxf(m, mx), alpha = __builtin_amdgcn_exp2f(m - mn); m = mn;
-            float rs = 0.f;
-#pragma unroll
-            for (int r = 0; r < 16; ++r) { p0[r] = __builtin_amdgcn_exp2f(p0[r] - mn); p1[r] = __builtin_amdgcn_exp2f(p1[r] - mn); rs += p0[r] + p1[r]; }
-            lsum = lsum * alpha + rs;
-#pragma unroll
-            for (int r = 0; r < 16; ++r) { o0[r] *= alpha; o1[r] *= alpha; }
-#pragma unroll
-            for (int s = 0; s < 4; ++s) {
-                u32x4 pw;
-                if (s == 0) { pw.x = cvt_pk_bf16(p0[0], p0[1]); pw.y = cvt_pk_bf16(p0[2], p0[3]); pw.z = cvt_pk_bf16(p0[4], p0[5]); pw.w = cvt_pk_bf16(p0[6], p0[7]); }
-                else if (s == 1) { pw.x = cvt_pk_bf16(p0[8], p0[9]); pw.y = cvt_pk_bf16(p0[10], p0[11]); pw.z = cvt_pk_bf16(p0[12], p0[13]); pw.w = cvt_pk_bf16(p0[14], p0[15]); }
-                else if (s == 2) { pw.x = cvt_pk_bf16(p1[0], p1[1]); pw.y = cvt_pk_bf16(p1[2], p1[3]); pw.z = cvt_pk_bf16(p1[4], p1[5]); pw.w = cvt_pk_bf16(p1[6], p1[7]); }
-                else { pw.x = cvt_pk_bf16(p1[8], p1[9]); pw.y = cvt_pk_bf16(p1[10], p1[11]); pw.z = cvt_pk_bf16(p1[12], p1[13]); pw.w = cvt_pk_bf16(p1[14], p1[15]); }
-                const bf16x8 pb = __builtin_bit_cast(bf16x8, pw);
-                const LAS unsigned char* vb = kb + VOFF + q * 136 + (16 * s + 4 * hi) * 2;
-                const s16x4 l0 = *(const LAS s16x4*)(vb), h0 = *(const LAS s16x4*)(vb + 16);
-                const s16x4 l1 = *(const LAS s16x4*)(vb + 32 * 136), h1 = *(const LAS s16x4*)(vb + 32 * 136 + 16);
-                const bf16x8 va0 = (bf16x8){l0[0], l0[1], l0[2], l0[3], h0[0], h0[1], h0[2], h0[3]};
-                const bf16x8 va1 = (bf16x8){l1[0], l1[1], l1[2], l1[3], h1[0], h1[1], h1[2], h1[3]};
-                o0 = __builtin_amdgcn_mfma_f32_32x32x16_bf16(va0, pb, o0, 0, 0, 0);
-                o1 = __builtin_amdgcn_mfma_f32_32x32x16_bf16(va1, pb, o1, 0, 0, 0);
-            }
-            if (more) { LAS unsigned char* nb = lds + ((t + 1) & 1) * BUF;
-                *(LAS u32x4*)(nb + kkey0 * 208 + kpart0 * 16) = kr0; if (tid < 256) *(LAS u32x4*)(nb + kkey1 * 208 + kpart1 * 16) = kr1;
-                *(LAS u32x2*)(nb + VOFF + vd * 136 + vpart * 16) = (u32x2){vr.x, vr.y}; *(LAS u32x2*)(nb + VOFF + vd * 136 + vpart * 16 + 8) = (u32x2){vr.z, vr.w}; }
-            __syncthreads();
+            SBAR();
+            const LAS unsigned char* kn = lds + ((t + 1) & 3) * KSLOT + kro;
+            bf16x8 kfa[6], kfb[6];
+#pragma unroll
+            for (int d0 = 0; d0 < 3; ++d0) { kfa[2 * d0] = *(const LAS bf16x8*)(kn + d0 * 32); kfa[2 * d0 + 1] = *(const LAS bf16x8*)(kn + 32 * 208 + d0 * 32); }
+            SBAR();
+            f32x16 pn0, pn1; const float nm = -m;
+#pragma unroll
+            for (int r = 0; r < 16; ++r) { pn0[r] = nm; pn1[r] = nm; }
+            pn0 = __builtin_amdgcn_mfma_f32_32x32x16_bf16(kfa[0], qf[0], pn0, 0, 0, 0); EXP2(pc0, 0); SBAR();
+#pragma unroll
+            for (int d0 = 3; d0 < 6; ++d0) { kfb[2 * (d0 - 3)] = *(const LAS bf16x8*)(kn + d0 * 32); kfb[2 * (d0 - 3) + 1] = *(const LAS bf16x8*)(kn + 32 * 208 + d0 * 32); }
+            SBAR();
+            pn1 = __builtin_amdgcn_mfma_f32_32x32x16_bf16(kfa[1], qf[0], pn1, 0, 0, 0); EXP2(pc0, 2); SBAR();
+            pn0 = __builtin_amdgcn_mfma_f32_32x32x16_bf16(kfa[2], qf[1], pn0, 0, 0, 0); EXP2(pc0, 4); EXP2(pc0, 6); SBAR();
+            pn1 = __builtin_amdgcn_mfma_f32_32x32x16_bf16(kfa[3], qf[1], pn1, 0, 0, 0); EXP2(pc0, 8); SBAR();
+            pn0 = __builtin_amdgcn_mfma_f32_32x32x16_bf16(kfa[4], qf[2], pn0, 0, 0, 0); EXP2(pc0, 10); EXP2(pc0, 12); SBAR();
+            pn1 = __builtin_amdgcn_mfma_f32_32x32x16_bf16(kfa[5], qf[2], pn1, 0, 0, 0); EXP2(pc0, 14); SBAR();
+            const LAS unsigned char* vb = lds + (t & 3) * VSLOT;
+            bf16x8 va[8];
+#pragma unroll
+            for (int s = 0; s < 4; ++s) { va[2 * s] = *(const LAS bf16x8*)(vb + vro[s]); va[2 * s + 1] = *(const LAS bf16x8*)(vb + vro[s] + 32 * 128); }
+            SBAR();
+            pn0 = __builtin_amdgcn_mfma_f32_32x32x16_bf16(kfb[0], qf[3], pn0, 0, 0, 0); EXP2(pc1, 0); EXP2(pc1, 2); SBAR();
+            pn1 = __builtin_amdgcn_mfma_f32_32x32x16_bf16(kfb[1], qf[3], pn1, 0, 0, 0); EXP2(pc1, 4); SBAR();
+            pn0 = __builtin_amdgcn_mfma_f32_32x32x16_bf16(kfb[2], qf[4], pn0, 0, 0, 0); EXP2(pc1, 6); EXP2(pc1, 8); SBAR();
+            pn1 = __builtin_amdgcn_mfma_f32_32x32x16_bf16(kfb[3], qf[4], pn1, 0, 0, 0); EXP2(pc1, 10); SBAR();
+            pn0 = __builtin_amdgcn_mfma_f32_32x32x16_bf16(kfb[4], qf[5], pn0, 0, 0, 0); EXP2(pc1, 12); SBAR();
+            pn1 = __builtin_amdgcn_mfma_f32_32x32x16_bf16(kfb[5], qf[5], pn1, 0, 0, 0); EXP2(pc1, 14); SBAR();
+            { const bf16x8 pb0 = PKP(pc0, 0);
+              o0 = __builtin_amdgcn_mfma_f32_32x32x16_bf16(va[0], pb0, o0, 0, 0, 0); o1 = __builtin_amdgcn_mfma_f32_32x32x16_bf16(va[1], pb0, o1, 0, 0, 0);
+              const bf16x8 pb1 = PKP(pc0, 8);
+              o0 = __builtin_amdgcn_mfma_f32_32x32x16_bf16(va[2], pb1, o0, 0, 0, 0); o1 = __builtin_amdgcn_mfma_f32_32x32x16_bf16(va[3], pb1, o1, 0, 0, 0);
+              const bf16x8 pb2 = PKP(pc1, 0);
+              o0 = __builtin_amdgcn_mfma_f32_32x32x16_bf16(va[4], pb2, o0, 0, 0, 0); o1 = __builtin_amdgcn_mfma_f32_32x32x16_bf16(va[5], pb2, o1, 0, 0, 0);
+              const bf16x8 pb3 = PKP(pc1, 8);
+              o0 = __builtin_amdgcn_mfma_f32_32x32x16_bf16(va[6], pb3, o0, 0, 0, 0); o1 = __builtin_amdgcn_mfma_f32_32x32x16_bf16(va[7], pb3, o1, 0, 0, 0); }
+            if (k2) asm volatile("s_waitcnt vmcnt(6) lgkmcnt(0)\n\ts_barrier" ::: "memory");
+            else asm volatile("s_waitcnt vmcnt(4) lgkmcnt(0)\n\ts_barrier" ::: "memory");
+            pc0 = pn0; pc1 = pn1;
         }
+        lsum += rs2.x + rs2.y;
         const float lt = lsum + __shfl_xor(lsum, 32); const float il = 1.0f / lt;
         bf16_t* op = MIX + qrow * 1024 + h * 64 + 4 * hi;
 #pragma unroll
@@ -669,7 +727,13 @@
             w1.x = cvt_pk_bf16(o1[4 * g] * il, o1[4 * g + 1] * il); w1.y = cvt_pk_bf16(o1[4 * g + 2] * il, o1[4 * g + 3] * il);
             *(u32x2*)(op + 8 * g) = w0; *(u32x2*)(op + 32 + 8 * g) = w1;
         }
-    }
+        asm volatile("s_waitcnt vmcnt(0) lgkmcnt(0)\n\ts_barrier" ::: "memory");
+    }
+#undef DMA_K
+#undef DMA_V
+#undef SBAR
+#undef EXP2
+#undef PKP
 }
 
 __global__ void __launch_bounds__(NTHR, 2) fwd_kernel(Args a) {
@@ -688,6 +752,7 @@
     unsigned char* ws = a.ws;
     const float* mod = (const float*)(ws + WS_MOD);
     bf16_t* XN = (bf16_t*)(ws + WS_A);
+    bf16_t* XB = (bf16_t*)(ws + WS_XB);
 
     p0_prologue(a, lds, tid, lane, wave);
     grid.sync();
@@ -713,13 +778,13 @@
     for (int p_ = 0; p_ < PROBE_ATTN; ++p_) attn_phase(a, lds, tid, lane, wave);
     GSYNC();
     { pg8::ProbStd p = pg8::make_std(ws + WS_A, 1024, ws + WS_WO, 1024, 1024); pg8::StaticOrder S; S.init(ML, 1024, G, cu);
-      pg8::EpiResid E{a.in[0], a.out, mod + 2 * 1024, 6144}; pg8::gemm_phase<pg8::EpiResid, pg8::ProbStd, true>(lds, p, S, E); }
+      typedef pg8::EpiResid<float, bf16_t> EP; EP E{a.in[0], XB, mod + 2 * 1024, 6144}; pg8::gemm_phase<EP, pg8::ProbStd, true>(lds, p, S, E); }
     GSYNC();
 #pragma unroll
     for (int layer = 0; layer < 2; ++layer) {
         const float* modl = mod + layer * 3 * 6144;
         if (layer == 1) {
-            norm_pass(a.out, ML, XN, a.in[6] + 1024, modl, 0, -1, lane, wave);
+            norm_pass_b(XB, ML, XN, a.in[6] + 1024, modl, 0, lane, wave);
             GSYNC();
             { pg8::ProbG1 p{(const char*)(ws + WS_WC), (const char*)XN, 1024, 1024 * 2, 64 * 2048, (size_t)128 * 1024 * 2, (size_t)2048};
               pg8::StaticOrder S; S.init(2048, 16384, G, cu);
@@ -730,16 +795,17 @@
             GSYNC();
             { pg8::ProbG3 p{(const char*)(ws + WS_W2D), (const char*)(ws + WS_G2), 128, 128 * 2, 128 * 128 * 2, (size_t)128 * 128 * 2, (size_t)128 * 128 * 128 * 2};
               pg8::StaticOrder S; S.init(256, 262144, G, cu);
-              pg8::EpiG3 E{a.out, modl + 2 * 1024, 6144}; pg8::gemm_phase<pg8::EpiG3, pg8::ProbG3, true>(lds, p, S, E); }
+              pg8::EpiG3 E{XB, modl + 2 * 1024, 6144}; pg8::gemm_phase<pg8::EpiG3, pg8::ProbG3, true>(lds, p, S, E); }
             GSYNC();
         }
-        norm_pass(a.out, ML, XN, a.in[7] + layer * 1024, modl, 3, -1, lane, wave);
+        norm_pass_b(XB, ML, XN, a.in[7] + layer * 1024, modl, 3, lane, wave);
         GSYNC();
         { pg8::ProbStd p = pg8::make_std(XN, 1024, ws + WS_W13 + layer * W13_BYTES, 1024, 1024); pg8::StaticOrder S; S.init(ML, 2 * DFF, G, cu);
           pg8::EpiSwiglu E{(bf16_t*)(ws + WS_H)}; for (int p_ = 0; p_ < PROBE_FFNUP; ++p_) pg8::gemm_phase<pg8::EpiSwiglu, pg8::ProbStd, true>(lds, p, S, E); }
         GSYNC();
         { pg8::ProbStd p = pg8::make_std(ws + WS_H, DFF, ws + WS_W2 + layer * W2_BYTES, DFF, DFF); pg8::StaticOrder S; S.init(ML, 1024, G, cu);
-          pg8::EpiResid E{a.out, a.out, modl + 5 * 1024, 6144}; pg8::gemm_phase<pg8::EpiResid, pg8::ProbStd, true>(lds, p, S, E); }
+          if (layer == 0) { typedef pg8::EpiResid<bf16_t, bf16_t> EP; EP E{XB, XB, modl + 5 * 1024, 6144}; pg8::gemm_phase<EP, pg8::ProbStd, true>(lds, p, S, E); }
+          else { typedef pg8::EpiResid<bf16_t, float> EP; EP E{XB, a.out, modl + 5 * 1024, 6144}; pg8::gemm_phase<EP, pg8::ProbStd, true>(lds, p, S, E); } }
         if (layer == 0) GSYNC();
     }
 }
```

New measurement: 1.410 ms. -8.3%, faster.
